# Kernel tuning notes

Hardware: AMD Instinct MI355X
Metric: run time of the kernel (lower is better)

## Reference

```python
"""Hybrid bidirectional encoder layer (Hymba-style parallel head groups) applied to two request batches with shared weights.

Inputs:  x_prompt (BATCH, SEQ, D_MODEL), x_sample (DEC_BATCH, DEC_SEQ, D_MODEL), per-layer weights stacked on a leading DEPTH axis.
Outputs: (y_prompt (BATCH, SEQ, D_MODEL), y_sample (DEC_BATCH, DEC_SEQ, D_MODEL)).

Per layer:
  h = RMSNorm(x); one combined input projection -> [q_A | k_A | v_A | q_B | k_B | v_B]
  mixer A: LongNet mixture of dilated sliding-window attentions, (window, dilation) in (128,1),(512,4),(2048,16),
           keys at offsets +-d, +-2d, ... up to window/2 on each side plus self, taken by stride; the three results are
           merged with weights proportional to their softmax denominators. QK-norm, ALiBi on true distance.
  mixer B: banded grouped-query attention, |t-s| <= 128, learned per-head sink logit, QK-norm, ALiBi.
  each mixer output is RMS-normalised, concatenated and passed through one output projection; residual add.
  channel mixer: RMSNorm -> up-projection (gate|value) -> centred depthwise conv (width 3) -> SiLU(gate)*value -> down; residual add.
"""
import jax, jax.numpy as jnp
from jax import lax
import numpy as np

D_MODEL = 1024
BATCH = 1
SEQ = 16384
DEPTH = 1
DEC_BATCH = 16
DEC_SEQ = 2048

HEAD_DIM = 64
N_HEADS_A = 8
N_HEADS_B = 8
N_KV_B = 2
WIDTH_A = N_HEADS_A * HEAD_DIM
WIDTH_B = N_HEADS_B * HEAD_DIM
KV_WIDTH_B = N_KV_B * HEAD_DIM
MIX_WIDTH = WIDTH_A + WIDTH_B
IN_WIDTH = 3 * WIDTH_A + WIDTH_B + 2 * KV_WIDTH_B
DILATED_CONFIGS = ((128, 1), (512, 4), (2048, 16))
WINDOW_B = 128
D_FF = 2816
CONV_WIDTH = 3
EPS = 1e-6
NEG_INF = -1e30


def alibi_slopes():
    n = N_HEADS_A + N_HEADS_B
    h = np.arange(1, n + 1, dtype=np.float32)
    s = np.exp2(-8.0 * h / n).astype(np.float32)
    return jnp.asarray(s[N_HEADS_B:]), jnp.asarray(s[:N_HEADS_B])


def rms_norm(x, g):
    xf = x.astype(jnp.float32)
    y = xf * lax.rsqrt(jnp.mean(xf * xf, axis=-1, keepdims=True) + EPS)
    return (y * g.astype(jnp.float32)).astype(x.dtype)


def banded_attention(q, k, v, key_valid, radius, dist_scale, slopes, sink=None):
    """Bidirectional banded attention with |offset| <= radius, computed in blocks of size radius.
    q: (N, L, G, R, dh); k, v: (N, L, G, dh); key_valid: (N, L) bool; slopes: (G, R);
    dist_scale converts offsets to true token distance for ALiBi; sink: (G, R) or None.
    Returns out (N, L, G, R, dh) float32 and log-denominator lse (N, L, G, R) float32."""
    n, L, G, R, dh = q.shape
    blk = radius
    nb = -(-L // blk)
    pad = nb * blk - L
    q = jnp.pad(q, ((0, 0), (0, pad), (0, 0), (0, 0), (0, 0)))
    kv_pad = ((0, 0), (blk, pad + blk), (0, 0), (0, 0))
    k = jnp.pad(k, kv_pad)
    v = jnp.pad(v, kv_pad)
    valid = jnp.pad(key_valid, ((0, 0), (blk, pad + blk)))

    def windows(a):
        a = a.reshape((n, nb + 2, blk) + a.shape[2:])
        return jnp.concatenate([a[:, :-2], a[:, 1:-1], a[:, 2:]], axis=2)

    kw, vw, mw = windows(k), windows(v), windows(valid)
    qb = q.reshape(n, nb, blk, G, R, dh)
    s = jnp.einsum('nbqgrd,nbkgd->nbgrqk', qb, kw).astype(jnp.float32) * (dh ** -0.5)
    rel = jnp.arange(3 * blk)[None, :] - blk - jnp.arange(blk)[:, None]
    dist = jnp.abs(rel).astype(jnp.float32) * dist_scale
    s = s - slopes.astype(jnp.float32)[:, :, None, None] * dist
    allowed = (jnp.abs(rel) <= radius)[None, None, None, None] & mw[:, :, None, None, None, :]
    s = jnp.where(allowed, s, NEG_INF)
    m = jnp.max(s, axis=-1)
    if sink is not None:
        sk = sink.astype(jnp.float32)[None, None, :, :, None]
        m = jnp.maximum(m, sk)
    p = jnp.exp(s - m[..., None])
    denom = jnp.sum(p, axis=-1)
    if sink is not None:
        denom = denom + jnp.exp(sk - m)
    o = jnp.einsum('nbgrqk,nbkgd->nbqgrd', p.astype(v.dtype), vw).astype(jnp.float32)
    denom_t = jnp.transpose(denom, (0, 1, 4, 2, 3))
    m_t = jnp.transpose(m, (0, 1, 4, 2, 3))
    o = o / denom_t[..., None]
    lse = m_t + jnp.log(denom_t)
    o = o.reshape(n, nb * blk, G, R, dh)[:, :L]
    lse = lse.reshape(n, nb * blk, G, R)[:, :L]
    return o, lse


def dilated_attention(q, k, v, slopes):
    """Mixture of dilated sliding windows. q, k, v: (B, S, H, dh); slopes: (H,). Returns (B, S, H, dh) float32."""
    b, S, H, dh = q.shape
    outs, lses = [], []
    for window, d in DILATED_CONFIGS:
        radius = window // (2 * d)
        Sd = -(-S // d) * d
        pad = ((0, 0), (0, Sd - S), (0, 0), (0, 0))

        def split(a):
            a = a.reshape((b, Sd // d, d) + a.shape[2:])
            a = jnp.swapaxes(a, 1, 2)
            return a.reshape((b * d, Sd // d) + a.shape[3:])

        def merge(a):
            a = a.reshape((b, d, Sd // d) + a.shape[2:])
            a = jnp.swapaxes(a, 1, 2)
            return a.reshape((b, Sd) + a.shape[3:])[:, :S]

        valid = jnp.broadcast_to(jnp.arange(Sd) < S, (b, Sd))
        qs = split(jnp.pad(q, pad))[:, :, :, None]
        ks = split(jnp.pad(k, pad))
        vs = split(jnp.pad(v, pad))
        o, lse = banded_attention(qs, ks, vs, split(valid), radius, float(d), slopes[:, None])
        outs.append(merge(o[:, :, :, 0]))
        lses.append(merge(lse[:, :, :, 0]))
    w = jax.nn.softmax(jnp.stack(lses, axis=0), axis=0)
    return jnp.sum(w[..., None] * jnp.stack(outs, axis=0), axis=0)


def encoder_layer(x, norm1, w_in, q_norm_a, k_norm_a, q_norm_b, k_norm_b, sink_b,
                  out_norm_a, out_norm_b, w_out, norm2, w_up, conv_w, conv_b, w_down):
    b, S, _ = x.shape
    slopes_a, slopes_b = alibi_slopes()
    h = rms_norm(x, norm1)
    proj = h @ w_in
    cuts = [WIDTH_A, 2 * WIDTH_A, 3 * WIDTH_A, 3 * WIDTH_A + WIDTH_B, 3 * WIDTH_A + WIDTH_B + KV_WIDTH_B]
    qa, ka, va, qb, kb, vb = jnp.split(proj, cuts, axis=-1)

    qa = rms_norm(qa.reshape(b, S, N_HEADS_A, HEAD_DIM), q_norm_a)
    ka = rms_norm(ka.reshape(b, S, N_HEADS_A, HEAD_DIM), k_norm_a)
    va = va.reshape(b, S, N_HEADS_A, HEAD_DIM)
    ya = dilated_attention(qa, ka, va, slopes_a).astype(x.dtype).reshape(b, S, WIDTH_A)

    rep = N_HEADS_B // N_KV_B
    qb = rms_norm(qb.reshape(b, S, N_KV_B, rep, HEAD_DIM), q_norm_b)
    kb = rms_norm(kb.reshape(b, S, N_KV_B, HEAD_DIM), k_norm_b)
    vb = vb.reshape(b, S, N_KV_B, HEAD_DIM)
    valid = jnp.ones((b, S), dtype=bool)
    yb, _ = banded_attention(qb, kb, vb, valid, WINDOW_B, 1.0,
                             slopes_b.reshape(N_KV_B, rep), sink_b.reshape(N_KV_B, rep))
    yb = yb.astype(x.dtype).reshape(b, S, WIDTH_B)

    y = jnp.concatenate([rms_norm(ya, out_norm_a), rms_norm(yb, out_norm_b)], axis=-1)
    x = x + y @ w_out

    u = rms_norm(x, norm2) @ w_up
    half = CONV_WIDTH // 2
    up = jnp.pad(u, ((0, 0), (half, half), (0, 0)))
    c = conv_b
    for j in range(CONV_WIDTH):
        c = c + up[:, j:j + S] * conv_w[j]
    gate, val = jnp.split(c, 2, axis=-1)
    return x + (jax.nn.silu(gate) * val) @ w_down


def setup_inputs(seed: int = 0) -> dict:
    key = jax.random.key(seed)
    ks = jax.random.split(key, 20)
    f32 = jnp.float32

    def nrm(k, shape, scale):
        return jax.random.normal(k, shape, f32) * scale

    def gain(k, shape):
        return 1.0 + 0.02 * jax.random.normal(k, shape, f32)

    return {
        'x_prompt': nrm(ks[0], (BATCH, SEQ, D_MODEL), 1.0),
        'x_sample': nrm(ks[1], (DEC_BATCH, DEC_SEQ, D_MODEL), 1.0),
        'norm1': gain(ks[2], (DEPTH, D_MODEL)),
        'w_in': nrm(ks[3], (DEPTH, D_MODEL, IN_WIDTH), D_MODEL ** -0.5),
        'q_norm_a': gain(ks[4], (DEPTH, HEAD_DIM)),
        'k_norm_a': gain(ks[5], (DEPTH, HEAD_DIM)),
        'q_norm_b': gain(ks[6], (DEPTH, HEAD_DIM)),
        'k_norm_b': gain(ks[7], (DEPTH, HEAD_DIM)),
        'sink_b': nrm(ks[8], (DEPTH, N_HEADS_B), 0.1),
        'out_norm_a': gain(ks[9], (DEPTH, WIDTH_A)),
        'out_norm_b': gain(ks[10], (DEPTH, WIDTH_B)),
        'w_out': nrm(ks[11], (DEPTH, MIX_WIDTH, D_MODEL), MIX_WIDTH ** -0.5),
        'norm2': gain(ks[12], (DEPTH, D_MODEL)),
        'w_up': nrm(ks[13], (DEPTH, D_MODEL, 2 * D_FF), D_MODEL ** -0.5),
        'conv_w': nrm(ks[14], (DEPTH, CONV_WIDTH, 2 * D_FF), CONV_WIDTH ** -0.5),
        'conv_b': nrm(ks[15], (DEPTH, 2 * D_FF), 0.02),
        'w_down': nrm(ks[16], (DEPTH, D_FF, D_MODEL), D_FF ** -0.5),
    }


def reference(x_prompt, x_sample, norm1, w_in, q_norm_a, k_norm_a, q_norm_b, k_norm_b, sink_b,
              out_norm_a, out_norm_b, w_out, norm2, w_up, conv_w, conv_b, w_down):
    y_prompt = x_prompt
    y_sample = x_sample
    for l in range(DEPTH):
        layer_args = (norm1[l], w_in[l], q_norm_a[l], k_norm_a[l], q_norm_b[l], k_norm_b[l], sink_b[l],
                      out_norm_a[l], out_norm_b[l], w_out[l], norm2[l], w_up[l], conv_w[l], conv_b[l], w_down[l])
        y_prompt = encoder_layer(y_prompt, *layer_args)
        y_sample = encoder_layer(y_sample, *layer_args)
    return (y_prompt, y_sample)
```

## Files before the change

kernel.hip:

```cpp
#include <hip/hip_runtime.h>
#include <hip/hip_cooperative_groups.h>
#include <cstdio>
#include <cstdint>
namespace cg = cooperative_groups;
namespace pg8 {
#define PG8_LAS __attribute__((address_space(3)))
typedef unsigned short bf16_t;
typedef short bf16x8 __attribute__((ext_vector_type(8)));
typedef float f32x4 __attribute__((ext_vector_type(4)));
typedef unsigned u32x4 __attribute__((ext_vector_type(4)));
constexpr int BM = 256, BK = 64, HALF = 128, HTB = HALF * BK * 2  , STAGE_BYTES = 8 * HTB, NXCD = 8, WGM = 8;

__host__ __device__ __forceinline__ int lds_byte(int r, int c) { const int st = (r >> 4) * 2 + (c >> 5), rr = r & 15, cc = c & 31, ob = rr * 64 + cc * 2; return st * 1024 + (ob ^ (((ob >> 9) & 1) << 5)); }
__host__ __device__ __forceinline__ void stage_rc(int b, int& R, int& C) { const int st = b / 1024, sb = b % 1024, swz = sb ^ (((sb >> 9) & 1) << 5); R = (st >> 1) * 16 + swz / 64; C = (st & 1) * 32 + (swz % 64) / 2; }
__host__ __device__ __forceinline__ int perm32(int rho) { const int n = rho >> 4, i = rho & 15; return 8 * (i >> 2) + 4 * n + (i & 3); }

struct Unit { int pm, pn; };
struct Gemm { const bf16_t* A; const bf16_t* Bt; int M, N, K; int a_tile_rows; };

struct StaticOrder {
    int nM, nN, nwg, G, c;
    __host__ __device__ void init(int M, int N, int G_, int c_) { nM = M / BM; nN = N / BM; nwg = nM * nN; G = G_; c = c_; }
    __host__ __device__ bool next(int i, Unit& u) const {
        const long L = (long)i * G + c; if (L >= nwg) return false;
        int wgid = (int)L; { const int q = nwg / NXCD, r = nwg % NXCD, xcd = wgid % NXCD, off = wgid / NXCD; wgid = (xcd < r ? xcd * (q + 1) : r * (q + 1) + (xcd - r) * q) + off; }
        const int nig = WGM * nN, gid = wgid / nig, fm = gid * WGM, gsz = (nM - fm) < WGM ? (nM - fm) : WGM;
        u.pm = fm + ((wgid % nig) % gsz); u.pn = (wgid % nig) / gsz; return true;
    }
    __device__ __forceinline__ void a_ready(const Unit&) const {}
    __device__ __forceinline__ void done(const Unit&) const {}
};

__device__ __forceinline__ unsigned cvt_pk_bf16(float lo, float hi) { unsigned r; asm volatile("v_cvt_pk_bf16_f32 %0, %1, %2" : "=v"(r) : "v"(lo), "v"(hi)); return r; }
typedef float f32x2 __attribute__((ext_vector_type(2))); typedef __bf16 bf16x2_t __attribute__((ext_vector_type(2)));
__device__ __forceinline__ unsigned cvtpk(float lo, float hi) { f32x2 v = {lo, hi}; bf16x2_t b = __builtin_convertvector(v, bf16x2_t); return __builtin_bit_cast(unsigned, b); }
constexpr int MTOK = 49152, MPROMPT = 16384, DMODEL = 1024, DFF_ = 2816;
__device__ __forceinline__ u32x4 pack8(const f32x4 a, const f32x4 b) { u32x4 w; w.x = cvtpk(a[0], a[1]); w.y = cvtpk(a[2], a[3]); w.z = cvtpk(b[0], b[1]); w.w = cvtpk(b[2], b[3]); return w; }

struct EpiProj {
    static constexpr bool PERM = true, AFTER_DRAIN = false;
    bf16_t* O; int ldc;
    __device__ __forceinline__ void operator()(f32x4 (&acc)[2][2][4][2], const Unit& u, int wr, int wc, int fr, int fq, int wid, int lane) const {
        const int row0 = u.pm * BM + wr * 64 + fr, col0 = u.pn * BM + wc * 32 + 8 * fq;
#pragma unroll
        for (int ai = 0; ai < 2; ++ai)
#pragma unroll
            for (int m = 0; m < 4; ++m) { bf16_t* rowp = O + (size_t)(row0 + ai * HALF + m * 16) * ldc + col0;
#pragma unroll
                for (int bj = 0; bj < 2; ++bj) *(u32x4*)(rowp + bj * HALF) = pack8(acc[ai][bj][m][0], acc[ai][bj][m][1]); }
    }
};
struct EpiOut {
    static constexpr bool PERM = true, AFTER_DRAIN = false;
    const float* xp; const float* xs; float* out; bf16_t* xb; float* ssq;
    __device__ __forceinline__ void operator()(f32x4 (&acc)[2][2][4][2], const Unit& u, int wr, int wc, int fr, int fq, int wid, int lane) const {
        const int col0 = u.pn * BM + wc * 32 + 8 * fq;
#pragma unroll
        for (int ai = 0; ai < 2; ++ai)
#pragma unroll
            for (int m = 0; m < 4; ++m) { const int gr = u.pm * BM + ai * HALF + wr * 64 + m * 16 + fr;
                const float* xr = (gr < MPROMPT ? xp + (size_t)gr * DMODEL : xs + (size_t)(gr - MPROMPT) * DMODEL) + col0;
                float s = 0.f;
#pragma unroll
                for (int bj = 0; bj < 2; ++bj) { f32x4 a = *(const f32x4*)(xr + bj * HALF), b = *(const f32x4*)(xr + bj * HALF + 4);
                    a += acc[ai][bj][m][0]; b += acc[ai][bj][m][1];
                    s += (a[0] * a[0] + a[1] * a[1]) + (a[2] * a[2] + a[3] * a[3]) + (b[0] * b[0] + b[1] * b[1]) + (b[2] * b[2] + b[3] * b[3]);
                    float* o = out + (size_t)gr * DMODEL + col0 + bj * HALF; *(f32x4*)o = a; *(f32x4*)(o + 4) = b;
                    *(u32x4*)(xb + (size_t)gr * DMODEL + col0 + bj * HALF) = pack8(a, b); }
                s += __shfl_xor(s, 16); s += __shfl_xor(s, 32);
                if (fq == 0) unsafeAtomicAdd(ssq + gr, s);
                asm volatile("" ::: "memory"); }
    }
};
struct EpiDown {
    static constexpr bool PERM = true, AFTER_DRAIN = false;
    float* out;
    __device__ __forceinline__ void operator()(f32x4 (&acc)[2][2][4][2], const Unit& u, int wr, int wc, int fr, int fq, int wid, int lane) const {
        const int col0 = u.pn * BM + wc * 32 + 8 * fq;
#pragma unroll
        for (int ai = 0; ai < 2; ++ai)
#pragma unroll
            for (int m = 0; m < 4; ++m) { const int gr = u.pm * BM + ai * HALF + wr * 64 + m * 16 + fr;
                float* o = out + (size_t)gr * DMODEL + col0;
#pragma unroll
                for (int bj = 0; bj < 2; ++bj) { f32x4 a = *(const f32x4*)(o + bj * HALF), b = *(const f32x4*)(o + bj * HALF + 4);
                    a += acc[ai][bj][m][0]; b += acc[ai][bj][m][1]; *(f32x4*)(o + bj * HALF) = a; *(f32x4*)(o + bj * HALF + 4) = b; }
                asm volatile("" ::: "memory"); }
    }
};
__device__ __forceinline__ bool seq_first(int gr) { return gr == 0 || (gr >= MPROMPT && (gr & 2047) == 0); }
__device__ __forceinline__ bool seq_last(int gr) { return gr >= MPROMPT - 1 && (gr & 2047) == 2047; }
struct EpiUp {
    static constexpr bool PERM = true, AFTER_DRAIN = false;
    bf16_t* H; const float* ssq; const float* cw; const float* cb; PG8_LAS float* xch;
    __device__ __forceinline__ void operator()(f32x4 (&acc)[2][2][4][2], const Unit& u, int wr, int wc, int fr, int fq, int wid, int lane) const {
        const int lr0 = wr * 64 + fr, gr0 = 254 * u.pm - 1 + lr0;
#pragma unroll
        for (int ai = 0; ai < 2; ++ai)
#pragma unroll
            for (int m = 0; m < 4; ++m) { int gr = gr0 + ai * HALF + m * 16; gr = gr < 0 ? 0 : (gr > MTOK - 1 ? MTOK - 1 : gr);
                const float rs = __builtin_amdgcn_rsqf(ssq[gr] * (1.0f / DMODEL) + 1e-6f);
#pragma unroll
                for (int bj = 0; bj < 2; ++bj)
#pragma unroll
                    for (int n = 0; n < 2; ++n) acc[ai][bj][m][n] *= rs; }
#pragma unroll
        for (int ai = 0; ai < 2; ++ai) {
            if (fr == 0) { PG8_LAS float* p = xch + ((wid * 2 + ai) * 2 + 0) * 64 + 8 * fq;
#pragma unroll
                for (int bj = 0; bj < 2; ++bj)
#pragma unroll
                    for (int n = 0; n < 2; ++n) *(PG8_LAS f32x4*)(p + bj * 32 + 4 * n) = acc[ai][bj][0][n]; }
            if (fr == 15) { PG8_LAS float* p = xch + ((wid * 2 + ai) * 2 + 1) * 64 + 8 * fq;
#pragma unroll
                for (int bj = 0; bj < 2; ++bj)
#pragma unroll
                    for (int n = 0; n < 2; ++n) *(PG8_LAS f32x4*)(p + bj * 32 + 4 * n) = acc[ai][bj][3][n]; }
        }
        asm volatile("s_waitcnt lgkmcnt(0)" ::: "memory"); __builtin_amdgcn_s_barrier(); asm volatile("" ::: "memory");
        const int ow = (1 - wr) * 4 + wc;
        const int srcP = ((lane & 48) | ((fr + 15) & 15)) * 4, srcN = ((lane & 48) | ((fr + 1) & 15)) * 4;
        const int ch0 = 128 * u.pn + 32 * wc + 8 * fq;
#pragma unroll
        for (int n = 0; n < 2; ++n) {
            f32x4 w0[2], w1[2], w2[2], bb[2];
#pragma unroll
            for (int bj = 0; bj < 2; ++bj) { const int ch = ch0 + 4 * n + bj * DFF_;
                w0[bj] = *(const f32x4*)(cw + ch); w1[bj] = *(const f32x4*)(cw + 2 * DFF_ + ch); w2[bj] = *(const f32x4*)(cw + 4 * DFF_ + ch); bb[bj] = *(const f32x4*)(cb + ch); }
#pragma unroll
            for (int ai = 0; ai < 2; ++ai) {
                const int aiT = wr == 1 ? ai : ai - 1, aiB = wr == 0 ? ai : ai + 1;
#pragma unroll
                for (int m = 0; m < 4; ++m) {
                    const int lr = lr0 + ai * HALF + m * 16, gr = gr0 + ai * HALF + m * 16;
                    const bool first = seq_first(gr), last = seq_last(gr);
                    f32x4 c[2];
#pragma unroll
                    for (int bj = 0; bj < 2; ++bj) {
                        const f32x4 cur = acc[ai][bj][m][n];
                        f32x4 pv, nx;
#pragma unroll
                        for (int e = 0; e < 4; ++e) {
                            const float sP = (m > 0 && fr == 15) ? acc[ai][bj][m > 0 ? m - 1 : 0][n][e] : cur[e];
                            const float sN = (m < 3 && fr == 0) ? acc[ai][bj][m < 3 ? m + 1 : 3][n][e] : cur[e];
                            pv[e] = __builtin_bit_cast(float, __builtin_amdgcn_ds_bpermute(srcP, __builtin_bit_cast(int, sP)));
                            nx[e] = __builtin_bit_cast(float, __builtin_amdgcn_ds_bpermute(srcN, __builtin_bit_cast(int, sN))); }
                        if (m == 0) { const f32x4 top = (aiT >= 0) ? *(const PG8_LAS f32x4*)(xch + ((ow * 2 + (aiT < 0 ? 0 : aiT)) * 2 + 1) * 64 + 8 * fq + bj * 32 + 4 * n) : (f32x4){0.f, 0.f, 0.f, 0.f}; if (fr == 0) pv = top; }
                        if (m == 3) { const f32x4 bot = (aiB <= 1) ? *(const PG8_LAS f32x4*)(xch + ((ow * 2 + (aiB > 1 ? 1 : aiB)) * 2 + 0) * 64 + 8 * fq + bj * 32 + 4 * n) : (f32x4){0.f, 0.f, 0.f, 0.f}; if (fr == 15) nx = bot; }
                        if (first) pv = (f32x4){0.f, 0.f, 0.f, 0.f};
                        if (last) nx = (f32x4){0.f, 0.f, 0.f, 0.f};
                        c[bj] = bb[bj] + w0[bj] * pv + w1[bj] * cur + w2[bj] * nx;
                    }
                    f32x4 hv;
#pragma unroll
                    for (int e = 0; e < 4; ++e) { const float g = c[0][e]; hv[e] = g * __builtin_amdgcn_rcpf(1.0f + __builtin_amdgcn_exp2f(-1.4426950408889634f * g)) * c[1][e]; }
                    f32x2 pk; pk.x = __builtin_bit_cast(float, cvtpk(hv[0], hv[1])); pk.y = __builtin_bit_cast(float, cvtpk(hv[2], hv[3]));
                    if (lr >= 1 && lr <= 254 && gr < MTOK) *(f32x2*)(H + (size_t)gr * DFF_ + ch0 + 4 * n) = pk;
                    asm volatile("" ::: "memory");
                }
            }
        }
    }
};
template <class Epi, class Sched, bool ALIGN_EPI = false, bool SP2 = false>
__device__ __forceinline__ void gemm_phase(PG8_LAS unsigned char* lds, const Gemm g, const Sched& S, const Epi& E) {
    const int tid = threadIdx.x, wid = __builtin_amdgcn_readfirstlane(tid >> 6), lane = tid & 63, wr = wid >> 2, wc = wid & 3, fr = lane & 15, fq = lane >> 4;
    const int K = g.K, nt = K / BK;
    unsigned voffA[2], voffB[2];
#pragma unroll
    for (int i = 0; i < 2; ++i) { int R, C; stage_rc(tid * 16 + i * 8192, R, C); const int Rb = Epi::PERM ? ((R & ~31) + perm32(R & 31)) : R;
        voffA[i] = (unsigned)(R * K + C) * 2u; voffB[i] = (unsigned)(Rb * K + C) * 2u; }
    const size_t kstep = (size_t)(BK * 2);
    const size_t hstep = (size_t)HALF * K * 2;
    const size_t tstep = 2 * hstep; const size_t tstepA = (size_t)g.a_tile_rows * K * 2;
    const unsigned ldsw = (unsigned)wid * 1024u;
    const int aoff = lds_byte(wr * 64 + fr, fq * 8), boff = lds_byte(wc * 32 + fr, fq * 8);
#define PG8_SA(b, h) (((b) * 2 + (h)) * HTB)
#define PG8_SB(b, h) ((4 + (b) * 2 + (h)) * HTB)
#define PG8_STAGE(bufoff, gbase, voff) do { _Pragma("unroll") for (int _i = 0; _i < 2; ++_i) \
        __builtin_amdgcn_global_load_lds((const unsigned*)((const char*)(gbase) + (voff)[_i]), (PG8_LAS unsigned*)(lds + (bufoff) + ldsw + _i * 8192), 16, 0, 0); } while (0)
#define PG8_LDA(dst, b, h) do { _Pragma("unroll") for (int m = 0; m < 4; ++m) _Pragma("unroll") for (int k = 0; k < 2; ++k) dst[m][k] = *(const PG8_LAS bf16x8*)(lds + PG8_SA(b, h) + aoff + m * 2048 + k * 1024); } while (0)
#define PG8_LDB(dst, b, h) do { _Pragma("unroll") for (int n = 0; n < 2; ++n) _Pragma("unroll") for (int k = 0; k < 2; ++k) dst[n][k] = *(const PG8_LAS bf16x8*)(lds + PG8_SB(b, h) + boff + n * 2048 + k * 1024); } while (0)
#define PG8_MMA(ai, bj, At, Bt) do { __builtin_amdgcn_s_setprio(1); _Pragma("unroll") for (int m = 0; m < 4; ++m) _Pragma("unroll") for (int n = 0; n < 2; ++n) _Pragma("unroll") for (int k = 0; k < 2; ++k) \
        acc[ai][bj][m][n] = __builtin_amdgcn_mfma_f32_16x16x32_bf16(Bt[n][k], At[m][k], acc[ai][bj][m][n], 0, 0, 0); __builtin_amdgcn_s_setprio(0); } while (0)
#define PG8_WAIT_V(n) asm volatile("s_waitcnt vmcnt(" #n ")" ::: "memory")
#define PG8_WAIT_L(n) asm volatile("s_waitcnt lgkmcnt(" #n ")" ::: "memory")
#define PG8_BAR __builtin_amdgcn_s_barrier()
#define PG8_SCHED __builtin_amdgcn_sched_barrier(0)
    Unit cur, nxt; int ui = 0;
    if (!S.next(0, cur)) return;
    f32x4 acc[2][2][4][2];
#pragma unroll
    for (int a = 0; a < 2; ++a)
#pragma unroll
        for (int b = 0; b < 2; ++b)
#pragma unroll
            for (int m = 0; m < 4; ++m)
#pragma unroll
                for (int n = 0; n < 2; ++n) acc[a][b][m][n] = (f32x4){0.f, 0.f, 0.f, 0.f};
    bf16x8 At[4][2], B0[2][2], B1[2][2];
    const char* cA = (const char*)g.A + (size_t)cur.pm * tstepA; const char* cB = (const char*)g.Bt + (size_t)cur.pn * tstep;
    S.a_ready(cur);
    if constexpr (SP2) {
        PG8_STAGE(PG8_SB(0, 0), cB, voffB); PG8_STAGE(PG8_SB(0, 1), cB + hstep, voffB); PG8_STAGE(PG8_SA(0, 0), cA, voffA); PG8_STAGE(PG8_SA(0, 1), cA + hstep, voffA);
        if (wr == 1) PG8_BAR;
        PG8_WAIT_V(2); PG8_BAR;
        PG8_STAGE(PG8_SB(1, 0), cB + kstep, voffB); PG8_STAGE(PG8_SA(1, 0), cA + kstep, voffA); PG8_STAGE(PG8_SB(1, 1), cB + hstep + kstep, voffB);
        PG8_WAIT_V(6); PG8_BAR;
    } else {
        PG8_STAGE(PG8_SB(0, 0), cB, voffB); PG8_STAGE(PG8_SA(0, 0), cA, voffA); PG8_STAGE(PG8_SB(0, 1), cB + hstep, voffB); PG8_STAGE(PG8_SA(0, 1), cA + hstep, voffA);
        if (wr == 1) PG8_BAR;
        PG8_WAIT_V(4); PG8_BAR;
        PG8_STAGE(PG8_SB(1, 0), cB + kstep, voffB); PG8_STAGE(PG8_SA(1, 0), cA + kstep, voffA); PG8_STAGE(PG8_SB(1, 1), cB + hstep + kstep, voffB);
        PG8_WAIT_V(6); PG8_BAR;
    }
    for (;;) {
        const bool has_next = S.next(ui + 1, nxt);
        const char* nA = has_next ? (const char*)g.A + (size_t)nxt.pm * tstepA : cA; const char* nB = has_next ? (const char*)g.Bt + (size_t)nxt.pn * tstep : cB;
        for (int t = 0; t < nt; t += 2) {
            const bool last = (t == nt - 2);
            const char* a1 = cA + (size_t)(t + 1) * kstep;
            const char* a2 = last ? nA : cA + (size_t)(t + 2) * kstep; const char* b2 = last ? nB : cB + (size_t)(t + 2) * kstep;
            const char* a3 = a2 + kstep; const char* b3 = b2 + kstep;
            if (last && has_next) S.a_ready(nxt);
            if constexpr (SP2) {
            PG8_LDB(B0, 0, 0); PG8_LDB(B1, 0, 1); PG8_SCHED; PG8_LDA(At, 0, 0); PG8_STAGE(PG8_SA(1, 1), a1 + hstep, voffA);
            PG8_WAIT_V(8); PG8_WAIT_L(0); PG8_BAR; PG8_MMA(0, 0, At, B0); PG8_MMA(0, 1, At, B1); PG8_BAR; PG8_SCHED;
            PG8_LDA(At, 0, 1); PG8_STAGE(PG8_SB(0, 0), b2, voffB); PG8_STAGE(PG8_SB(0, 1), b2 + hstep, voffB); PG8_STAGE(PG8_SA(0, 0), a2, voffA);
            PG8_WAIT_V(8); PG8_WAIT_L(0); PG8_BAR; PG8_MMA(1, 0, At, B0); PG8_MMA(1, 1, At, B1); PG8_BAR; PG8_SCHED;
            PG8_LDB(B0, 1, 0); PG8_LDB(B1, 1, 1); PG8_SCHED; PG8_LDA(At, 1, 0); PG8_STAGE(PG8_SA(0, 1), a2 + hstep, voffA);
            PG8_WAIT_V(8); PG8_WAIT_L(0); PG8_BAR; PG8_MMA(0, 0, At, B0); PG8_MMA(0, 1, At, B1); PG8_BAR; PG8_SCHED;
            PG8_LDA(At, 1, 1); PG8_STAGE(PG8_SB(1, 0), b3, voffB); PG8_STAGE(PG8_SB(1, 1), b3 + hstep, voffB); PG8_STAGE(PG8_SA(1, 0), a3, voffA);
            PG8_WAIT_V(8); PG8_WAIT_L(0); PG8_BAR; PG8_MMA(1, 0, At, B0); PG8_MMA(1, 1, At, B1); PG8_BAR; PG8_SCHED;
            } else {
            PG8_LDB(B0, 0, 0); PG8_SCHED; PG8_LDA(At, 0, 0); PG8_STAGE(PG8_SA(1, 1), a1 + hstep, voffA);
            PG8_WAIT_L(8); PG8_BAR; PG8_WAIT_L(0); PG8_MMA(0, 0, At, B0); PG8_BAR; PG8_SCHED;
            PG8_LDB(B1, 0, 1); PG8_STAGE(PG8_SB(0, 0), b2, voffB);
            PG8_BAR; PG8_WAIT_L(0); PG8_MMA(0, 1, At, B1); PG8_BAR;
            PG8_LDA(At, 0, 1); PG8_STAGE(PG8_SA(0, 0), a2, voffA);
            PG8_BAR; PG8_WAIT_L(0); PG8_MMA(1, 0, At, B0); PG8_BAR; PG8_SCHED;
            PG8_STAGE(PG8_SB(0, 1), b2 + hstep, voffB);
            PG8_WAIT_V(6); PG8_BAR; PG8_MMA(1, 1, At, B1); PG8_BAR;
            PG8_LDB(B0, 1, 0); PG8_SCHED; PG8_LDA(At, 1, 0); PG8_STAGE(PG8_SA(0, 1), a2 + hstep, voffA);
            PG8_WAIT_L(8); PG8_BAR; PG8_WAIT_L(0); PG8_MMA(0, 0, At, B0); PG8_BAR; PG8_SCHED;
            PG8_LDB(B1, 1, 1); PG8_STAGE(PG8_SB(1, 0), b3, voffB);
            PG8_BAR; PG8_WAIT_L(0); PG8_MMA(0, 1, At, B1); PG8_BAR;
            PG8_LDA(At, 1, 1); PG8_STAGE(PG8_SA(1, 0), a3, voffA);
            PG8_BAR; PG8_WAIT_L(0); PG8_MMA(1, 0, At, B0); PG8_BAR; PG8_SCHED;
            PG8_STAGE(PG8_SB(1, 1), b3 + hstep, voffB);
            PG8_WAIT_V(6); PG8_BAR; PG8_MMA(1, 1, At, B1); PG8_BAR;
            }
        }
        if constexpr (ALIGN_EPI) { if (wr == 0) PG8_BAR; }
        if constexpr (!Epi::AFTER_DRAIN) { E(acc, cur, wr, wc, fr, fq, wid, lane); S.done(cur); }
        if (!has_next) break;
#pragma unroll
        for (int a = 0; a < 2; ++a)
#pragma unroll
            for (int b = 0; b < 2; ++b)
#pragma unroll
                for (int m = 0; m < 4; ++m)
#pragma unroll
                    for (int n = 0; n < 2; ++n) acc[a][b][m][n] = (f32x4){0.f, 0.f, 0.f, 0.f};
        cur = nxt; cA = nA; cB = nB; ++ui;
        if constexpr (ALIGN_EPI) { if (wr == 1) PG8_BAR; }
    }
    PG8_WAIT_V(0);
    if constexpr (!ALIGN_EPI) { if (wr == 0) PG8_BAR; }
    PG8_BAR;
    if constexpr (Epi::AFTER_DRAIN) { E.fused(acc, cur, wr, wc, fr, fq, lds, wid, lane); S.done(cur); }
#undef PG8_SA
#undef PG8_SB
#undef PG8_STAGE
#undef PG8_LDA
#undef PG8_LDB
#undef PG8_MMA
#undef PG8_WAIT_V
#undef PG8_WAIT_L
#undef PG8_BAR
#undef PG8_SCHED
}
}
#ifndef PG8_SP2
#define PG8_SP2 true
#endif
#ifndef PG8_ALIGN
#define PG8_ALIGN true
#endif

constexpr int NWAVES = 8;
constexpr int DM = 1024, M = 49152, MP = 16384, INW = 2304, DFF = 2816, UPW = 5632;
constexpr int QA_OFF = 0, KA_OFF = 512, VA_OFF = 1024, QB_OFF = 1536, KB_OFF = 2048, VB_OFF = 2176;
constexpr int UP_TILES_M = 194;
constexpr float EPS = 1e-6f, LOG2E = 1.4426950408889634f;

constexpr size_t MiB = 1u << 20;
constexpr size_t WS_SSQ = 0;
constexpr size_t WS_BAR = 1 * MiB;
constexpr size_t WS_WIN = 2 * MiB, WS_WOUT = 7 * MiB, WS_WUP = 9 * MiB, WS_WDN = 20 * MiB;
constexpr size_t WS_XN = 32 * MiB;
constexpr size_t WS_PROJ = 130 * MiB;
constexpr size_t WS_OA = 346 * MiB;
constexpr size_t WS_H = 226 * MiB;
constexpr size_t WS_LA = 490 * MiB;
constexpr size_t WS_END = 496 * MiB;
static_assert(WS_XN + (size_t)(M + 256) * DM * 2 <= WS_PROJ && WS_PROJ + (size_t)M * INW * 2 <= WS_OA && WS_OA + 3 * (size_t)M * 512 * 2 <= WS_LA && WS_H + (size_t)M * DFF * 2 <= WS_LA && WS_PROJ + (size_t)M * DM * 2 <= WS_H, "d_ws map");

constexpr int RING_BYTES = 131072, XCH_OFF = RING_BYTES, MISC_OFF = XCH_OFF + 8192, LDS_BYTES = 147456;

#define LAS __attribute__((address_space(3)))
typedef unsigned short bf16;
typedef unsigned v4u __attribute__((ext_vector_type(4)));
typedef float f32x4 __attribute__((ext_vector_type(4)));
typedef float f32x16 __attribute__((ext_vector_type(16)));
typedef short bf16x8 __attribute__((ext_vector_type(8)));
typedef short s16x4 __attribute__((ext_vector_type(4)));
using pg8::cvtpk;
__device__ __forceinline__ float bf_lo(unsigned w) { return __uint_as_float(w << 16); }
__device__ __forceinline__ float bf_hi(unsigned w) { return __uint_as_float(w & 0xffff0000u); }
__device__ __forceinline__ float wave_sum(float v) {
#pragma unroll
    for (int o = 1; o < 64; o <<= 1) v += __shfl_xor(v, o);
    return v;
}
__device__ __forceinline__ float wave_max(float v) {
#pragma unroll
    for (int o = 1; o < 64; o <<= 1) v = fmaxf(v, __shfl_xor(v, o));
    return v;
}

#define GAS __attribute__((address_space(1)))
#define RLX_AGENT __ATOMIC_RELAXED, __HIP_MEMORY_SCOPE_AGENT
#define XB_TMO      128
#define XB_XCNT(j)  (256  + 64 * (j))
#define XB_XSUB(j)  (1280 + 64 * (j))
#define XB_XGEN(j)  (2304 + 64 * (j))
#define XB_TOP      3328
#define XB_TOPGEN   3392
#define XCD_BAR_WORDS 3456
#define XB_SPIN_CAP (1u << 18)

__device__ __forceinline__ unsigned xb_ld(unsigned* p)              { return __hip_atomic_load(p, __ATOMIC_RELAXED, __HIP_MEMORY_SCOPE_AGENT); }
__device__ __forceinline__ unsigned xb_add(unsigned* p, unsigned v) { return __hip_atomic_fetch_add(p, v, __ATOMIC_RELAXED, __HIP_MEMORY_SCOPE_AGENT); }
__device__ __forceinline__ unsigned xb_xcc_id() { return (unsigned)__builtin_amdgcn_s_getreg((3 << 11) | 20) & 0xFu; }
#define XB_SPIN(cond, bar) do { unsigned _sp = 0; while (cond) { __builtin_amdgcn_s_sleep(1); \
    if ((++_sp & 255u) == 0u) { if (xb_ld(&(bar)[XB_TMO])) break; if (_sp > XB_SPIN_CAP) { atomicAdd(&(bar)[XB_TMO], 1u); break; } } } } while (0)

struct XcdBarrier {
    unsigned* bar; unsigned x;
    volatile LAS unsigned* st;
};

__device__ __forceinline__ XcdBarrier xcd_barrier_post(unsigned* bar, volatile LAS unsigned* st) {
    XcdBarrier b; b.bar = bar; b.x = xb_xcc_id(); b.st = st;
    if (threadIdx.x == 0) (void)xb_add(&bar[XB_XCNT(b.x)], 1u);
    return b;
}
__device__ __forceinline__ void xcd_barrier_complete(unsigned* bar, unsigned x, unsigned& nloc, unsigned& nx) {
    const unsigned G = gridDim.x * gridDim.y * gridDim.z;
    unsigned sum, cnt, mine, sp = 0u;
    for (;;) {
        sum = 0u; cnt = 0u; mine = 0u;
#pragma unroll
        for (unsigned j = 0; j < 16; ++j) { const unsigned c = xb_ld(&bar[XB_XCNT(j)]); sum += c; cnt += (c > 0u) ? 1u : 0u; mine = (j == x) ? c : mine; }
        if (sum == G) break;
        __builtin_amdgcn_s_sleep(1);
        if ((++sp & 255u) == 0u) { if (xb_ld(&bar[XB_TMO])) break; if (sp > XB_SPIN_CAP) { atomicAdd(&bar[XB_TMO], 1u); break; } }
    }
    nloc = mine > 0u ? mine : 1u; nx = cnt > 0u ? cnt : 1u;
}

__device__ __forceinline__ void xcd_barrier(const XcdBarrier& b) {
    asm volatile("s_waitcnt vmcnt(0)" ::: "memory");
    __syncthreads();
    if (threadIdx.x == 0) {
        unsigned* bar = b.bar;
        __builtin_amdgcn_s_waitcnt(0);
        unsigned nloc = b.st[0], nx = b.st[1];
        if (nloc == 0u) { xcd_barrier_complete(bar, b.x, nloc, nx); b.st[0] = nloc; b.st[1] = nx; }
        const unsigned old = xb_add(&bar[XB_XSUB(b.x)], 1u);
        const unsigned gen = old / nloc;
        if (old + 1u == (gen + 1u) * nloc) {
            __builtin_amdgcn_fence(__ATOMIC_RELEASE, "agent");
            asm volatile("s_waitcnt vmcnt(0)" ::: "memory");
            const unsigned og = xb_add(&bar[XB_TOP], 1u);
            const unsigned tg = og / nx;
            if (og + 1u == (tg + 1u) * nx) xb_add(&bar[XB_TOPGEN], 1u);
            else XB_SPIN(xb_ld(&bar[XB_TOPGEN]) == tg, bar);
            __builtin_amdgcn_fence(__ATOMIC_ACQUIRE, "agent");
            xb_add(&bar[XB_XGEN(b.x)], 1u);
            asm volatile("s_waitcnt vmcnt(0)" ::: "memory");
        } else {
            XB_SPIN(xb_ld(&bar[XB_XGEN(b.x)]) == gen, bar);
            __builtin_amdgcn_fence(__ATOMIC_ACQUIRE, "agent");
            asm volatile("s_waitcnt vmcnt(0)" ::: "memory");
        }
    }
    __syncthreads();
}

template <int MAP  >
__device__ __forceinline__ void p0_transpose_item(const float* W, int K, int N, bf16* WT, const float* kgain, LAS float* scr, int item, int lane) {
    const int nblk = N / 32, kb = item / nblk, nb = item % nblk, k0 = 64 * kb, n0 = 32 * nb;
#pragma unroll 8
    for (int i = 0; i < 32; ++i) { const int kk = 2 * i + (lane >> 5); float v = W[(size_t)(k0 + kk) * N + n0 + (lane & 31)]; if (kgain) v *= kgain[k0 + kk]; scr[kk * 33 + (lane & 31)] = v; }
    asm volatile("s_waitcnt lgkmcnt(0)" ::: "memory");
    const int c = lane & 7;
    int r0 = n0;
    if (MAP == 1) r0 = n0 < DFF ? ((n0 >> 7) * 256 + (n0 & 127)) : ((((n0 - DFF) >> 7) * 256) + 128 + ((n0 - DFF) & 127));
#pragma unroll
    for (int j = 0; j < 4; ++j) { const int n = (lane >> 3) + 8 * j; const LAS float* s = scr + (8 * c) * 33 + n;
        v4u o; o.x = cvtpk(s[0 * 33], s[1 * 33]); o.y = cvtpk(s[2 * 33], s[3 * 33]); o.z = cvtpk(s[4 * 33], s[5 * 33]); o.w = cvtpk(s[6 * 33], s[7 * 33]);
        *(v4u*)(WT + (size_t)(r0 + n) * K + k0 + 8 * c) = o; }
    asm volatile("s_waitcnt lgkmcnt(0)" ::: "memory");
}
__device__ __forceinline__ void rms_row_to_bf16(const float* xrow, const float* g, bf16* orow, int lane) {
    const f32x4* xr = (const f32x4*)xrow + lane; const f32x4* gr = (const f32x4*)g + lane;
    f32x4 v[4]; float s = 0.f;
#pragma unroll
    for (int j = 0; j < 4; ++j) { v[j] = xr[64 * j]; s += (v[j].x * v[j].x + v[j].y * v[j].y) + (v[j].z * v[j].z + v[j].w * v[j].w); }
    const float rstd = __builtin_amdgcn_rsqf(wave_sum(s) * (1.f / DM) + EPS);
    unsigned long long* o8 = (unsigned long long*)orow + lane;
#pragma unroll
    for (int j = 0; j < 4; ++j) { const f32x4 gg = gr[64 * j]; o8[64 * j] = (unsigned long long)cvtpk(v[j].x * rstd * gg.x, v[j].y * rstd * gg.y) | ((unsigned long long)cvtpk(v[j].z * rstd * gg.z, v[j].w * rstd * gg.w) << 32); }
}

__device__ __forceinline__ void rms_rows4_to_bf16(const float* xrow, const float* g, bf16* orow, int lane) {
    f32x4 v[4][4]; float s[4];
#pragma unroll
    for (int k = 0; k < 4; ++k)
#pragma unroll
        for (int j = 0; j < 4; ++j) v[k][j] = ((const f32x4*)(xrow + (size_t)k * DM) + lane)[64 * j];
    f32x4 gg[4];
#pragma unroll
    for (int j = 0; j < 4; ++j) gg[j] = ((const f32x4*)g + lane)[64 * j];
#pragma unroll
    for (int k = 0; k < 4; ++k) { s[k] = 0.f;
#pragma unroll
        for (int j = 0; j < 4; ++j) s[k] += (v[k][j].x * v[k][j].x + v[k][j].y * v[k][j].y) + (v[k][j].z * v[k][j].z + v[k][j].w * v[k][j].w); }
#pragma unroll
    for (int o = 1; o < 64; o <<= 1) {
#pragma unroll
        for (int k = 0; k < 4; ++k) s[k] += __shfl_xor(s[k], o); }
#pragma unroll
    for (int k = 0; k < 4; ++k) { const float rstd = __builtin_amdgcn_rsqf(s[k] * (1.f / DM) + EPS);
        unsigned long long* o8 = (unsigned long long*)(orow + (size_t)k * DM) + lane;
#pragma unroll
        for (int j = 0; j < 4; ++j) o8[64 * j] = (unsigned long long)cvtpk(v[k][j].x * rstd * gg[j].x, v[k][j].y * rstd * gg[j].y) | ((unsigned long long)cvtpk(v[k][j].z * rstd * gg[j].z, v[k][j].w * rstd * gg[j].w) << 32); }
}

template <int NKEYS, int NTHR>
__device__ __forceinline__ void stage_kv(LAS unsigned char* Kl, LAS unsigned char* Vl, const bf16* proj, int kcol, int vcol, int tok0, int dshift, int kidx0, int Ls, const float* gk, int t) {
    constexpr int NIT = NKEYS * 8 / NTHR;
    const int c = t & 7;
    const f32x4 g0 = *(const f32x4*)(gk + 8 * c), g1 = *(const f32x4*)(gk + 8 * c + 4);
    v4u kr[NIT], vr[NIT];
#pragma unroll
    for (int it = 0; it < NIT; ++it) { const int rho = (it * NTHR + t) >> 3, kidx = kidx0 + rho; const bool ok = (unsigned)kidx < (unsigned)Ls;
        const bf16* rowp = proj + (size_t)(tok0 + ((ok ? kidx : 0) << dshift)) * INW + 8 * c;
        kr[it] = *(const v4u*)(rowp + kcol); vr[it] = *(const v4u*)(rowp + vcol);
        if (!ok) { kr[it] = (v4u){0u, 0u, 0u, 0u}; vr[it] = (v4u){0u, 0u, 0u, 0u}; } }
#pragma unroll
    for (int it = 0; it < NIT; ++it) { const int rho = (it * NTHR + t) >> 3;
        float f[8] = {bf_lo(kr[it].x), bf_hi(kr[it].x), bf_lo(kr[it].y), bf_hi(kr[it].y), bf_lo(kr[it].z), bf_hi(kr[it].z), bf_lo(kr[it].w), bf_hi(kr[it].w)};
        float ss = (f[0] * f[0] + f[1] * f[1]) + (f[2] * f[2] + f[3] * f[3]) + (f[4] * f[4] + f[5] * f[5]) + (f[6] * f[6] + f[7] * f[7]);
        ss += __shfl_xor(ss, 1); ss += __shfl_xor(ss, 2); ss += __shfl_xor(ss, 4);
        const float rs = __builtin_amdgcn_rsqf(ss * (1.f / 64.f) + EPS);
        v4u o; o.x = cvtpk(f[0] * rs * g0.x, f[1] * rs * g0.y); o.y = cvtpk(f[2] * rs * g0.z, f[3] * rs * g0.w); o.z = cvtpk(f[4] * rs * g1.x, f[5] * rs * g1.y); o.w = cvtpk(f[6] * rs * g1.z, f[7] * rs * g1.w);
        *(LAS v4u*)(Kl + rho * 128 + 16 * (c ^ ((rho >> 1) & 7))) = o;
        *(LAS v4u*)(Vl + (c >> 2) * (NKEYS * 64) + rho * 64 + (c & 3) * 16) = vr[it]; }
}
__device__ __forceinline__ void load_q(bf16x8 (&qf)[4], const bf16* qrow  , const float* gq, int lane) {
    const int hi = lane >> 5;
    v4u raw[4]; float ss = 0.f;
#pragma unroll
    for (int d0 = 0; d0 < 4; ++d0) { raw[d0] = *(const v4u*)(qrow + 16 * d0 + 8 * hi);
        const float a0 = bf_lo(raw[d0].x), a1 = bf_hi(raw[d0].x), a2 = bf_lo(raw[d0].y), a3 = bf_hi(raw[d0].y), a4 = bf_lo(raw[d0].z), a5 = bf_hi(raw[d0].z), a6 = bf_lo(raw[d0].w), a7 = bf_hi(raw[d0].w);
        ss += (a0 * a0 + a1 * a1) + (a2 * a2 + a3 * a3) + (a4 * a4 + a5 * a5) + (a6 * a6 + a7 * a7); }
    ss += __shfl_xor(ss, 32);
    const float rs = __builtin_amdgcn_rsqf(ss * (1.f / 64.f) + EPS) * (0.125f * LOG2E);
#pragma unroll
    for (int d0 = 0; d0 < 4; ++d0) { const f32x4 g0 = *(const f32x4*)(gq + 16 * d0 + 8 * hi), g1 = *(const f32x4*)(gq + 16 * d0 + 8 * hi + 4);
        v4u o; o.x = cvtpk(bf_lo(raw[d0].x) * rs * g0.x, bf_hi(raw[d0].x) * rs * g0.y); o.y = cvtpk(bf_lo(raw[d0].y) * rs * g0.z, bf_hi(raw[d0].y) * rs * g0.w);
        o.z = cvtpk(bf_lo(raw[d0].z) * rs * g1.x, bf_hi(raw[d0].z) * rs * g1.y); o.w = cvtpk(bf_lo(raw[d0].w) * rs * g1.z, bf_hi(raw[d0].w) * rs * g1.w);
        qf[d0] = __builtin_bit_cast(bf16x8, o); }
}
typedef short v4i16_t __attribute__((ext_vector_type(4)));
__device__ __forceinline__ s16x4 vtr(const LAS unsigned char* p) { return __builtin_bit_cast(s16x4, __builtin_amdgcn_ds_read_tr16_b64_v4i16((LAS v4i16_t*)p)); }
template <int NT, int R>
__device__ __forceinline__ void attn_task(const LAS unsigned char* Kl, const LAS unsigned char* Vl, int vhs, int row0, int kidx_t0, int Ls, const bf16x8 (&qf)[4], float slope2, float negM, f32x16 (&o)[2], float& l, int lane) {
    const int q = lane & 31, hi = lane >> 5;
    const int vlane = (4 * hi + ((lane & 15) >> 2)) * 64 + (16 * ((lane >> 4) & 1) + 4 * (lane & 3)) * 2;
#pragma unroll 1
    for (int j = 0; j < NT; ++j) {
        const int rb = row0 + 32 * j, krow = rb + q, sw = (krow >> 1) & 7;
        const LAS unsigned char* kp = Kl + krow * 128;
        f32x16 s = {0.f, 0.f, 0.f, 0.f, 0.f, 0.f, 0.f, 0.f, 0.f, 0.f, 0.f, 0.f, 0.f, 0.f, 0.f, 0.f};
#pragma unroll
        for (int d0 = 0; d0 < 4; ++d0) { const bf16x8 kf = *(const LAS bf16x8*)(kp + 16 * ((2 * d0 + hi) ^ sw)); s = __builtin_amdgcn_mfma_f32_32x32x16_bf16(kf, qf[d0], s, 0, 0, 0); }
        float pr[16];
#pragma unroll
        for (int r = 0; r < 16; ++r) { const int cr = (r & 3) + 8 * (r >> 2) + 4 * hi, rel = 32 * j + cr - R - q, kidx = kidx_t0 + 32 * j + cr;
            const int arel = rel < 0 ? -rel : rel;
            const float t = s[r] - slope2 * (float)arel + negM;
            const bool ok = (arel <= R) && ((unsigned)kidx < (unsigned)Ls);
            const float p = ok ? __builtin_amdgcn_exp2f(t) : 0.f; l += p; pr[r] = p; }
        v4u w0, w1; w0.x = cvtpk(pr[0], pr[1]); w0.y = cvtpk(pr[2], pr[3]); w0.z = cvtpk(pr[4], pr[5]); w0.w = cvtpk(pr[6], pr[7]);
        w1.x = cvtpk(pr[8], pr[9]); w1.y = cvtpk(pr[10], pr[11]); w1.z = cvtpk(pr[12], pr[13]); w1.w = cvtpk(pr[14], pr[15]);
        const bf16x8 pa0 = __builtin_bit_cast(bf16x8, w0), pa1 = __builtin_bit_cast(bf16x8, w1);
        const LAS unsigned char* vp = Vl + rb * 64 + vlane;
#pragma unroll
        for (int dh = 0; dh < 2; ++dh)
#pragma unroll
            for (int s2 = 0; s2 < 2; ++s2) { const LAS unsigned char* vq = vp + dh * vhs + s2 * 16 * 64; const s16x4 lo = vtr(vq), h4 = vtr(vq + 8 * 64);
                const bf16x8 vf = (bf16x8){lo[0], lo[1], lo[2], lo[3], h4[0], h4[1], h4[2], h4[3]};
                o[dh] = __builtin_amdgcn_mfma_f32_32x32x16_bf16(s2 ? pa1 : pa0, vf, o[dh], 0, 0, 0); }
    }
}
__device__ __forceinline__ void store_partial(const f32x16 (&o)[2], float l, bf16* OB, float* LB, int tokq0, int dshift, int h, int lane) {
    const int hi = lane >> 5, d = lane & 31;
    l += __shfl_xor(l, 32);
    if (hi == 0) LB[(size_t)(tokq0 + (d << dshift)) * 8 + h] = l;
#pragma unroll
    for (int r = 0; r < 16; ++r) { const int qq = (r & 3) + 8 * (r >> 2) + 4 * hi; bf16* p = OB + (size_t)(tokq0 + (qq << dshift)) * 512 + h * 64 + d;
        p[0] = (bf16)(cvtpk(o[0][r], 0.f) & 0xffffu); p[32] = (bf16)(cvtpk(o[1][r], 0.f) & 0xffffu); }
}

struct Args { const float* in[17]; float* out; unsigned char* ws; };
__global__ void __launch_bounds__(NWAVES * 64, 2) fwd_megakernel(Args args) {
    extern __shared__ __attribute__((aligned(16))) unsigned char lds_raw[];
    cg::grid_group grid = cg::this_grid();
    LAS unsigned char* lds = (LAS unsigned char*)lds_raw;
    const int tid = threadIdx.x, lane = tid & 63, wave = __builtin_amdgcn_readfirstlane(tid >> 6);
    const int G = gridDim.x, bx = blockIdx.x;
    if (tid < 2) ((LAS unsigned*)(lds + MISC_OFF))[tid] = 0u;
    unsigned char* ws = args.ws;
    const float* xp = args.in[0]; const float* xs = args.in[1]; const float* norm1 = args.in[2]; const float* w_in = args.in[3];
    const float* qna = args.in[4]; const float* kna = args.in[5]; const float* qnb = args.in[6]; const float* knb = args.in[7]; const float* sinkb = args.in[8];
    const float* ona = args.in[9]; const float* onb = args.in[10]; const float* w_out = args.in[11]; const float* norm2 = args.in[12]; const float* w_up = args.in[13];
    const float* conv_w = args.in[14]; const float* conv_b = args.in[15]; const float* w_down = args.in[16];
    float* out = args.out;
    float* SSQ = (float*)(ws + WS_SSQ);
    bf16* WIN = (bf16*)(ws + WS_WIN); bf16* WOUT = (bf16*)(ws + WS_WOUT); bf16* WUP = (bf16*)(ws + WS_WUP); bf16* WDN = (bf16*)(ws + WS_WDN);
    bf16* XN = (bf16*)(ws + WS_XN) + DM;
    bf16* PROJ = (bf16*)(ws + WS_PROJ); bf16* Y = (bf16*)(ws + WS_PROJ);
    bf16* OA = (bf16*)(ws + WS_OA); bf16* OB = (bf16*)(ws + WS_XN) + DM; bf16* HB = (bf16*)(ws + WS_H);
    float* LA = (float*)(ws + WS_LA); float* LBp = LA + 3 * (size_t)M * 8;
    const int gw = bx * NWAVES + wave, NGW = G * NWAVES;

    {
        LAS float* scr = (LAS float*)(lds + wave * 16384);
        constexpr int I_IN = (DM / 64) * (INW / 32), I_OUT = (DM / 64) * (DM / 32), I_UP = (DM / 64) * (UPW / 32), I_DN = (DFF / 64) * (DM / 32);
        for (int it = gw; it < I_IN + I_OUT + I_UP + I_DN; it += NGW) {
            int r = it;
            if (r < I_IN) { p0_transpose_item<0>(w_in, DM, INW, WIN, nullptr, scr, r, lane); continue; } r -= I_IN;
            if (r < I_OUT) { p0_transpose_item<0>(w_out, DM, DM, WOUT, nullptr, scr, r, lane); continue; } r -= I_OUT;
            if (r < I_UP) { p0_transpose_item<1>(w_up, DM, UPW, WUP, norm2, scr, r, lane); continue; } r -= I_UP;
            p0_transpose_item<0>(w_down, DFF, DM, WDN, nullptr, scr, r, lane);
        }
        for (int m = gw * 4; m < M; m += NGW * 4) rms_rows4_to_bf16(m < MP ? xp + (size_t)m * DM : xs + (size_t)(m - MP) * DM, norm1, XN + (size_t)m * DM, lane);
        if (bx == 0) for (int i = tid; i < XCD_BAR_WORDS; i += 512) ((unsigned*)(ws + WS_BAR))[i] = 0u;
        for (int i = bx * 512 + tid; i < M; i += G * 512) SSQ[i] = 0.f;
    }
    grid.sync();
    XcdBarrier bar = xcd_barrier_post((unsigned*)(ws + WS_BAR), (volatile LAS unsigned*)(lds + MISC_OFF));

    {
        pg8::Gemm g{XN, WIN, M, INW, DM, 256}; pg8::StaticOrder S; S.init(M, INW, G, bx);
        pg8::EpiProj E{PROJ, INW};
        pg8::gemm_phase<pg8::EpiProj, pg8::StaticOrder, PG8_ALIGN, PG8_SP2>(lds, g, S, E);
    }
    xcd_barrier(bar);

    {
        const float gqa = fabsf(qna[lane]), gka = fabsf(kna[lane]);
        const float negMa = -8.0f * wave_max(gqa) * wave_max(gka) * LOG2E;
        const int half = wave >> 2, w4 = wave & 3, th = tid & 255;
        LAS unsigned char* Kl = lds + half * 65536; LAS unsigned char* Vl = Kl + 32768;
        for (int u = bx; u < 4608; u += G) {
            const int su = 2 * u + half, c = su / 3072, rem = su % 3072, h = rem / 384, gch = rem % 384;
            const int dshift = 2 * c;
            int seq0, S, lc; if (gch < 128) { seq0 = 0; S = 16384; lc = gch; } else { seq0 = MP + 2048 * ((gch - 128) >> 4); S = 2048; lc = (gch - 128) & 15; }
            const int Ls = S >> dshift, nch = Ls >> 7, res = lc / nch, cc = lc % nch;
            const int tok0 = seq0 + res;
            __syncthreads();
            stage_kv<256, 256>(Kl, Vl, PROJ, KA_OFF + h * 64, VA_OFF + h * 64, tok0, dshift, 128 * cc - 64, Ls, kna, th);
            const int iq0 = 128 * cc + 32 * w4;
            bf16x8 qf[4];
            load_q(qf, PROJ + (size_t)(tok0 + ((iq0 + (lane & 31)) << dshift)) * INW + QA_OFF + h * 64, qna, lane);
            __syncthreads();
            f32x16 o[2]; float l = 0.f;
#pragma unroll
            for (int r = 0; r < 16; ++r) { o[0][r] = 0.f; o[1][r] = 0.f; }
            const float slope2 = exp2f(-0.5f * (float)(h + 9)) * (float)(1 << dshift) * LOG2E;
            attn_task<5, 64>(Kl, Vl, 256 * 64, 32 * w4, iq0 - 64, Ls, qf, slope2, negMa, o, l, lane);
            store_partial(o, l, OA + (size_t)c * M * 512, LA + (size_t)c * M * 8, tok0 + (iq0 << dshift), dshift, h, lane);
        }
        const float gqb = fabsf(qnb[lane]), gkb = fabsf(knb[lane]);
        const float negMb = -8.0f * wave_max(gqb) * wave_max(gkb) * LOG2E;
        LAS unsigned char* Kb = lds; LAS unsigned char* Vb = lds + 40960;
        for (int u = bx; u < 1536; u += G) {
            const int g2 = u / 768, cb = u % 768;
            int seq0, S, lcb; if (cb < 256) { seq0 = 0; S = 16384; lcb = cb; } else { seq0 = MP + 2048 * ((cb - 256) >> 5); S = 2048; lcb = (cb - 256) & 31; }
            __syncthreads();
            stage_kv<320, 512>(Kb, Vb, PROJ, KB_OFF + g2 * 64, VB_OFF + g2 * 64, seq0, 0, 64 * lcb - 128, S, knb, tid);
            const int hb = 4 * g2 + (wave >> 1), iq0 = 64 * lcb + 32 * (wave & 1);
            bf16x8 qf[4];
            load_q(qf, PROJ + (size_t)(seq0 + iq0 + (lane & 31)) * INW + QB_OFF + hb * 64, qnb, lane);
            __syncthreads();
            f32x16 o[2]; float l = 0.f;
#pragma unroll
            for (int r = 0; r < 16; ++r) { o[0][r] = 0.f; o[1][r] = 0.f; }
            const float slope2 = exp2f(-0.5f * (float)(hb + 1)) * LOG2E;
            attn_task<9, 128>(Kb, Vb, 320 * 64, 32 * (wave & 1), iq0 - 128, S, qf, slope2, negMb, o, l, lane);
            store_partial(o, l, OB, LBp, seq0 + iq0, 0, hb, lane);
        }
        xcd_barrier(bar);
        {
            const int hh = lane >> 3;
            const float sinkterm = __builtin_amdgcn_exp2f(sinkb[hh] * LOG2E + negMb);
            const f32x4 ga0 = *(const f32x4*)(ona + 8 * lane), ga1 = *(const f32x4*)(ona + 8 * lane + 4), gb0 = *(const f32x4*)(onb + 8 * lane), gb1 = *(const f32x4*)(onb + 8 * lane + 4);
            for (int m0 = gw * 4; m0 < M; m0 += NGW * 4) {
                v4u wa[4][3], wb[4]; float la[4], lb[4];
#pragma unroll
                for (int k = 0; k < 4; ++k) { const int m = m0 + k; la[k] = 0.f;
#pragma unroll
                    for (int c = 0; c < 3; ++c) { wa[k][c] = *(const v4u*)(OA + ((size_t)c * M + m) * 512 + 8 * lane); la[k] += LA[((size_t)c * M + m) * 8 + hh]; }
                    wb[k] = *(const v4u*)(OB + (size_t)m * 512 + 8 * lane); lb[k] = LBp[(size_t)m * 8 + hh] + sinkterm; }
                float ya[4][8], yb[4][8], sa[4], sb[4];
#pragma unroll
                for (int k = 0; k < 4; ++k) { const float ia = 1.0f / la[k], ib = 1.0f / lb[k];
                    ya[k][0] = (bf_lo(wa[k][0].x) + bf_lo(wa[k][1].x) + bf_lo(wa[k][2].x)) * ia; ya[k][1] = (bf_hi(wa[k][0].x) + bf_hi(wa[k][1].x) + bf_hi(wa[k][2].x)) * ia;
                    ya[k][2] = (bf_lo(wa[k][0].y) + bf_lo(wa[k][1].y) + bf_lo(wa[k][2].y)) * ia; ya[k][3] = (bf_hi(wa[k][0].y) + bf_hi(wa[k][1].y) + bf_hi(wa[k][2].y)) * ia;
                    ya[k][4] = (bf_lo(wa[k][0].z) + bf_lo(wa[k][1].z) + bf_lo(wa[k][2].z)) * ia; ya[k][5] = (bf_hi(wa[k][0].z) + bf_hi(wa[k][1].z) + bf_hi(wa[k][2].z)) * ia;
                    ya[k][6] = (bf_lo(wa[k][0].w) + bf_lo(wa[k][1].w) + bf_lo(wa[k][2].w)) * ia; ya[k][7] = (bf_hi(wa[k][0].w) + bf_hi(wa[k][1].w) + bf_hi(wa[k][2].w)) * ia;
                    yb[k][0] = bf_lo(wb[k].x) * ib; yb[k][1] = bf_hi(wb[k].x) * ib; yb[k][2] = bf_lo(wb[k].y) * ib; yb[k][3] = bf_hi(wb[k].y) * ib;
                    yb[k][4] = bf_lo(wb[k].z) * ib; yb[k][5] = bf_hi(wb[k].z) * ib; yb[k][6] = bf_lo(wb[k].w) * ib; yb[k][7] = bf_hi(wb[k].w) * ib;
                    sa[k] = 0.f; sb[k] = 0.f;
#pragma unroll
                    for (int i = 0; i < 8; ++i) { sa[k] += ya[k][i] * ya[k][i]; sb[k] += yb[k][i] * yb[k][i]; } }
#pragma unroll
                for (int o = 1; o < 64; o <<= 1) {
#pragma unroll
                    for (int k = 0; k < 4; ++k) { sa[k] += __shfl_xor(sa[k], o); sb[k] += __shfl_xor(sb[k], o); } }
#pragma unroll
                for (int k = 0; k < 4; ++k) { const int m = m0 + k;
                    const float ra = __builtin_amdgcn_rsqf(sa[k] * (1.f / 512.f) + EPS), rb = __builtin_amdgcn_rsqf(sb[k] * (1.f / 512.f) + EPS);
                    v4u oa, ob;
                    oa.x = cvtpk(ya[k][0] * ra * ga0.x, ya[k][1] * ra * ga0.y); oa.y = cvtpk(ya[k][2] * ra * ga0.z, ya[k][3] * ra * ga0.w); oa.z = cvtpk(ya[k][4] * ra * ga1.x, ya[k][5] * ra * ga1.y); oa.w = cvtpk(ya[k][6] * ra * ga1.z, ya[k][7] * ra * ga1.w);
                    ob.x = cvtpk(yb[k][0] * rb * gb0.x, yb[k][1] * rb * gb0.y); ob.y = cvtpk(yb[k][2] * rb * gb0.z, yb[k][3] * rb * gb0.w); ob.z = cvtpk(yb[k][4] * rb * gb1.x, yb[k][5] * rb * gb1.y); ob.w = cvtpk(yb[k][6] * rb * gb1.z, yb[k][7] * rb * gb1.w);
                    *(v4u*)(Y + (size_t)m * DM + 8 * lane) = oa; *(v4u*)(Y + (size_t)m * DM + 512 + 8 * lane) = ob; }
            }
        }
    }
    xcd_barrier(bar);

    {
        pg8::Gemm g{Y, WOUT, M, DM, DM, 256}; pg8::StaticOrder S; S.init(M, DM, G, bx);
        pg8::EpiOut E{xp, xs, out, XN, SSQ};
        pg8::gemm_phase<pg8::EpiOut, pg8::StaticOrder, PG8_ALIGN, PG8_SP2>(lds, g, S, E);
    }
    xcd_barrier(bar);

    {
        pg8::Gemm g{XN - DM, WUP, UP_TILES_M * 256, UPW, DM, 254}; pg8::StaticOrder S; S.init(UP_TILES_M * 256, UPW, G, bx);
        pg8::EpiUp E{HB, SSQ, conv_w, conv_b, (LAS float*)(lds + XCH_OFF)};
        pg8::gemm_phase<pg8::EpiUp, pg8::StaticOrder, true, PG8_SP2>(lds, g, S, E);
    }
    xcd_barrier(bar);

    {
        pg8::Gemm g{HB, WDN, M, DM, DFF, 256}; pg8::StaticOrder S; S.init(M, DM, G, bx);
        pg8::EpiDown E{out};
        pg8::gemm_phase<pg8::EpiDown, pg8::StaticOrder, PG8_ALIGN, PG8_SP2>(lds, g, S, E);
    }
}

extern "C" void kernel_launch(void* const* d_in, const int* in_sizes, int n_in, void* d_out, int out_size, void* d_ws, size_t ws_size, hipStream_t stream) {
    static int grid = 0;
    if (grid == 0) {
        if (n_in != 17 || out_size != M * DM || ws_size < WS_END) { fprintf(stderr, "kernel_launch: unexpected shapes (n_in %d out %d ws %zu)\n", n_in, out_size, ws_size); grid = -1; return; }
        int dev = 0, cus = 0, per_cu = 0;
        hipGetDevice(&dev); hipDeviceGetAttribute(&cus, hipDeviceAttributeMultiprocessorCount, dev);
        if (hipFuncSetAttribute((const void*)fwd_megakernel, hipFuncAttributeMaxDynamicSharedMemorySize, LDS_BYTES) != hipSuccess) { fprintf(stderr, "kernel_launch: hipFuncSetAttribute failed\n"); grid = -1; return; }
        if (hipOccupancyMaxActiveBlocksPerMultiprocessor(&per_cu, (const void*)fwd_megakernel, NWAVES * 64, LDS_BYTES) != hipSuccess || per_cu < 1) { fprintf(stderr, "kernel_launch: occupancy query says %d\n", per_cu); per_cu = 1; }
        (void)hipGetLastError();
        grid = cus;
        fprintf(stderr, "kernel_launch: grid %d (per_cu %d)\n", grid, per_cu);
    }
    if (grid < 0) return;
    Args a{};
    for (int i = 0; i < 17; ++i) a.in[i] = (const float*)d_in[i];
    a.out = (float*)d_out; a.ws = (unsigned char*)d_ws;
    void* kargs[] = {&a};
    hipError_t e = hipLaunchCooperativeKernel((const void*)fwd_megakernel, dim3(grid), dim3(NWAVES * 64), kargs, LDS_BYTES, stream);
    if (e != hipSuccess) fprintf(stderr, "kernel_launch: cooperative launch failed: %s\n", hipGetErrorString(e));
}
```

Before: 1.768 ms.

## Prefetch next attention tile into registers, specialise band/edge masks, drop fp32 residual write

After: 1.668 ms. -5.6%, faster.

```diff
diff --git a/kernel.hip b/kernel.hip
--- a/kernel.hip
+++ b/kernel.hip
@@ -52,7 +52,7 @@
 };
 struct EpiOut {
     static constexpr bool PERM = true, AFTER_DRAIN = false;
-    const float* xp; const float* xs; float* out; bf16_t* xb; float* ssq;
+    const float* xp; const float* xs; bf16_t* xb; float* ssq;
     __device__ __forceinline__ void operator()(f32x4 (&acc)[2][2][4][2], const Unit& u, int wr, int wc, int fr, int fq, int wid, int lane) const {
         const int col0 = u.pn * BM + wc * 32 + 8 * fq;
 #pragma unroll
@@ -65,7 +65,6 @@
                 for (int bj = 0; bj < 2; ++bj) { f32x4 a = *(const f32x4*)(xr + bj * HALF), b = *(const f32x4*)(xr + bj * HALF + 4);
                     a += acc[ai][bj][m][0]; b += acc[ai][bj][m][1];
                     s += (a[0] * a[0] + a[1] * a[1]) + (a[2] * a[2] + a[3] * a[3]) + (b[0] * b[0] + b[1] * b[1]) + (b[2] * b[2] + b[3] * b[3]);
-                    float* o = out + (size_t)gr * DMODEL + col0 + bj * HALF; *(f32x4*)o = a; *(f32x4*)(o + 4) = b;
                     *(u32x4*)(xb + (size_t)gr * DMODEL + col0 + bj * HALF) = pack8(a, b); }
                 s += __shfl_xor(s, 16); s += __shfl_xor(s, 32);
                 if (fq == 0) unsafeAtomicAdd(ssq + gr, s);
@@ -74,16 +73,18 @@
 };
 struct EpiDown {
     static constexpr bool PERM = true, AFTER_DRAIN = false;
-    float* out;
+    const bf16_t* xb; float* out;
     __device__ __forceinline__ void operator()(f32x4 (&acc)[2][2][4][2], const Unit& u, int wr, int wc, int fr, int fq, int wid, int lane) const {
         const int col0 = u.pn * BM + wc * 32 + 8 * fq;
 #pragma unroll
         for (int ai = 0; ai < 2; ++ai)
 #pragma unroll
             for (int m = 0; m < 4; ++m) { const int gr = u.pm * BM + ai * HALF + wr * 64 + m * 16 + fr;
-                float* o = out + (size_t)gr * DMODEL + col0;
-#pragma unroll
-                for (int bj = 0; bj < 2; ++bj) { f32x4 a = *(const f32x4*)(o + bj * HALF), b = *(const f32x4*)(o + bj * HALF + 4);
+                float* o = out + (size_t)gr * DMODEL + col0; const bf16_t* xr = xb + (size_t)gr * DMODEL + col0;
+#pragma unroll
+                for (int bj = 0; bj < 2; ++bj) { const u32x4 w = *(const u32x4*)(xr + bj * HALF);
+                    f32x4 a = {__uint_as_float(w.x << 16), __uint_as_float(w.x & 0xffff0000u), __uint_as_float(w.y << 16), __uint_as_float(w.y & 0xffff0000u)};
+                    f32x4 b = {__uint_as_float(w.z << 16), __uint_as_float(w.z & 0xffff0000u), __uint_as_float(w.w << 16), __uint_as_float(w.w & 0xffff0000u)};
                     a += acc[ai][bj][m][0]; b += acc[ai][bj][m][1]; *(f32x4*)(o + bj * HALF) = a; *(f32x4*)(o + bj * HALF + 4) = b; }
                 asm volatile("" ::: "memory"); }
     }
@@ -164,7 +165,8 @@
 };
 template <class Epi, class Sched, bool ALIGN_EPI = false, bool SP2 = false>
 __device__ __forceinline__ void gemm_phase(PG8_LAS unsigned char* lds, const Gemm g, const Sched& S, const Epi& E) {
-    const int tid = threadIdx.x, wid = __builtin_amdgcn_readfirstlane(tid >> 6), lane = tid & 63, wr = wid >> 2, wc = wid & 3, fr = lane & 15, fq = lane >> 4;
+    int tid_ = threadIdx.x; asm volatile("" : "+v"(tid_));
+    const int tid = tid_, wid = __builtin_amdgcn_readfirstlane(tid >> 6), lane = tid & 63, wr = wid >> 2, wc = wid & 3, fr = lane & 15, fq = lane >> 4;
     const int K = g.K, nt = K / BK;
     unsigned voffA[2], voffB[2];
 #pragma unroll
@@ -450,31 +452,36 @@
 }
 
 template <int NKEYS, int NTHR>
-__device__ __forceinline__ void stage_kv(LAS unsigned char* Kl, LAS unsigned char* Vl, const bf16* proj, int kcol, int vcol, int tok0, int dshift, int kidx0, int Ls, const float* gk, int t) {
+__device__ __forceinline__ void stage_load(v4u (&kr)[NKEYS * 8 / NTHR], v4u (&vr)[NKEYS * 8 / NTHR], const bf16* proj, int kcol, int vcol, int tok0, int dshift, int kidx0, int Ls, int t) {
     constexpr int NIT = NKEYS * 8 / NTHR;
     const int c = t & 7;
-    const f32x4 g0 = *(const f32x4*)(gk + 8 * c), g1 = *(const f32x4*)(gk + 8 * c + 4);
-    v4u kr[NIT], vr[NIT];
 #pragma unroll
     for (int it = 0; it < NIT; ++it) { const int rho = (it * NTHR + t) >> 3, kidx = kidx0 + rho; const bool ok = (unsigned)kidx < (unsigned)Ls;
         const bf16* rowp = proj + (size_t)(tok0 + ((ok ? kidx : 0) << dshift)) * INW + 8 * c;
-        kr[it] = *(const v4u*)(rowp + kcol); vr[it] = *(const v4u*)(rowp + vcol);
-        if (!ok) { kr[it] = (v4u){0u, 0u, 0u, 0u}; vr[it] = (v4u){0u, 0u, 0u, 0u}; } }
-#pragma unroll
-    for (int it = 0; it < NIT; ++it) { const int rho = (it * NTHR + t) >> 3;
+        kr[it] = *(const v4u*)(rowp + kcol); vr[it] = *(const v4u*)(rowp + vcol); }
+}
+template <int NKEYS, int NTHR>
+__device__ __forceinline__ void stage_write(const v4u (&kr)[NKEYS * 8 / NTHR], const v4u (&vr)[NKEYS * 8 / NTHR], LAS unsigned char* Kl, LAS unsigned char* Vl, int kidx0, int Ls, const f32x4 g0, const f32x4 g1, int t) {
+    constexpr int NIT = NKEYS * 8 / NTHR;
+    const int c = t & 7;
+#pragma unroll
+    for (int it = 0; it < NIT; ++it) { const int rho = (it * NTHR + t) >> 3; const bool ok = (unsigned)(kidx0 + rho) < (unsigned)Ls;
         float f[8] = {bf_lo(kr[it].x), bf_hi(kr[it].x), bf_lo(kr[it].y), bf_hi(kr[it].y), bf_lo(kr[it].z), bf_hi(kr[it].z), bf_lo(kr[it].w), bf_hi(kr[it].w)};
         float ss = (f[0] * f[0] + f[1] * f[1]) + (f[2] * f[2] + f[3] * f[3]) + (f[4] * f[4] + f[5] * f[5]) + (f[6] * f[6] + f[7] * f[7]);
         ss += __shfl_xor(ss, 1); ss += __shfl_xor(ss, 2); ss += __shfl_xor(ss, 4);
-        const float rs = __builtin_amdgcn_rsqf(ss * (1.f / 64.f) + EPS);
+        const float rs = ok ? __builtin_amdgcn_rsqf(ss * (1.f / 64.f) + EPS) : 0.f;
         v4u o; o.x = cvtpk(f[0] * rs * g0.x, f[1] * rs * g0.y); o.y = cvtpk(f[2] * rs * g0.z, f[3] * rs * g0.w); o.z = cvtpk(f[4] * rs * g1.x, f[5] * rs * g1.y); o.w = cvtpk(f[6] * rs * g1.z, f[7] * rs * g1.w);
         *(LAS v4u*)(Kl + rho * 128 + 16 * (c ^ ((rho >> 1) & 7))) = o;
-        *(LAS v4u*)(Vl + (c >> 2) * (NKEYS * 64) + rho * 64 + (c & 3) * 16) = vr[it]; }
-}
-__device__ __forceinline__ void load_q(bf16x8 (&qf)[4], const bf16* qrow  , const float* gq, int lane) {
-    const int hi = lane >> 5;
-    v4u raw[4]; float ss = 0.f;
-#pragma unroll
-    for (int d0 = 0; d0 < 4; ++d0) { raw[d0] = *(const v4u*)(qrow + 16 * d0 + 8 * hi);
+        *(LAS v4u*)(Vl + (c >> 2) * (NKEYS * 64) + rho * 64 + (c & 3) * 16) = ok ? vr[it] : (v4u){0u, 0u, 0u, 0u}; }
+}
+__device__ __forceinline__ void load_q_raw(v4u (&raw)[4], const bf16* qrow, int lane) {
+#pragma unroll
+    for (int d0 = 0; d0 < 4; ++d0) raw[d0] = *(const v4u*)(qrow + 16 * d0 + 8 * (lane >> 5));
+}
+__device__ __forceinline__ void norm_q(bf16x8 (&qf)[4], const v4u (&raw)[4], const float* gq, int lane) {
+    const int hi = lane >> 5; float ss = 0.f;
+#pragma unroll
+    for (int d0 = 0; d0 < 4; ++d0) {
         const float a0 = bf_lo(raw[d0].x), a1 = bf_hi(raw[d0].x), a2 = bf_lo(raw[d0].y), a3 = bf_hi(raw[d0].y), a4 = bf_lo(raw[d0].z), a5 = bf_hi(raw[d0].z), a6 = bf_lo(raw[d0].w), a7 = bf_hi(raw[d0].w);
         ss += (a0 * a0 + a1 * a1) + (a2 * a2 + a3 * a3) + (a4 * a4 + a5 * a5) + (a6 * a6 + a7 * a7); }
     ss += __shfl_xor(ss, 32);
@@ -487,35 +494,54 @@
 }
 typedef short v4i16_t __attribute__((ext_vector_type(4)));
 __device__ __forceinline__ s16x4 vtr(const LAS unsigned char* p) { return __builtin_bit_cast(s16x4, __builtin_amdgcn_ds_read_tr16_b64_v4i16((LAS v4i16_t*)p)); }
-template <int NT, int R>
+template <int R, bool BAND, bool EDGE>
+__device__ __forceinline__ void attn_tile(const bf16x8 (&kf)[4], const LAS unsigned char* vq0, int vhs, int j, int kidx_t0, int Ls, const bf16x8 (&qf)[4], float base, float nslope, float negM, f32x16 (&o)[2], float& l, int hi) {
+    f32x16 s = {0.f, 0.f, 0.f, 0.f, 0.f, 0.f, 0.f, 0.f, 0.f, 0.f, 0.f, 0.f, 0.f, 0.f, 0.f, 0.f};
+#pragma unroll
+    for (int d0 = 0; d0 < 4; ++d0) s = __builtin_amdgcn_mfma_f32_32x32x16_bf16(kf[d0], qf[d0], s, 0, 0, 0);
+    if (negM != 0.f) {
+#pragma unroll
+        for (int r = 0; r < 16; ++r) s[r] += negM; }
+    const float basej = base + (float)(32 * j);
+    float pr[16];
+#pragma unroll
+    for (int r = 0; r < 16; ++r) { const float relf = basej + (float)((r & 3) + 8 * (r >> 2));
+        float p = __builtin_amdgcn_exp2f(__builtin_fmaf(__builtin_fabsf(relf), nslope, s[r]));
+        if (BAND) p = (__builtin_fabsf(relf) <= (float)R) ? p : 0.f;
+        if (EDGE) { const int kidx = kidx_t0 + 32 * j + (r & 3) + 8 * (r >> 2) + 4 * hi; p = ((unsigned)kidx < (unsigned)Ls) ? p : 0.f; }
+        l += p; pr[r] = p; }
+    v4u w0, w1; w0.x = cvtpk(pr[0], pr[1]); w0.y = cvtpk(pr[2], pr[3]); w0.z = cvtpk(pr[4], pr[5]); w0.w = cvtpk(pr[6], pr[7]);
+    w1.x = cvtpk(pr[8], pr[9]); w1.y = cvtpk(pr[10], pr[11]); w1.z = cvtpk(pr[12], pr[13]); w1.w = cvtpk(pr[14], pr[15]);
+    const bf16x8 pa0 = __builtin_bit_cast(bf16x8, w0), pa1 = __builtin_bit_cast(bf16x8, w1);
+    const LAS unsigned char* vq = vq0 + j * 2048;
+#pragma unroll
+    for (int dh = 0; dh < 2; ++dh)
+#pragma unroll
+        for (int s2 = 0; s2 < 2; ++s2) { const s16x4 lo = vtr(vq + dh * vhs + s2 * 1024), h4 = vtr(vq + dh * vhs + s2 * 1024 + 512);
+            const bf16x8 vf = (bf16x8){lo[0], lo[1], lo[2], lo[3], h4[0], h4[1], h4[2], h4[3]};
+            o[dh] = __builtin_amdgcn_mfma_f32_32x32x16_bf16(s2 ? pa1 : pa0, vf, o[dh], 0, 0, 0); }
+}
+template <int NT, int R, bool EDGE>
 __device__ __forceinline__ void attn_task(const LAS unsigned char* Kl, const LAS unsigned char* Vl, int vhs, int row0, int kidx_t0, int Ls, const bf16x8 (&qf)[4], float slope2, float negM, f32x16 (&o)[2], float& l, int lane) {
     const int q = lane & 31, hi = lane >> 5;
-    const int vlane = (4 * hi + ((lane & 15) >> 2)) * 64 + (16 * ((lane >> 4) & 1) + 4 * (lane & 3)) * 2;
+    const LAS unsigned char* vp = Vl + row0 * 64 + (4 * hi + ((lane & 15) >> 2)) * 64 + (16 * ((lane >> 4) & 1) + 4 * (lane & 3)) * 2;
+    const int sw = (q >> 1) & 7;
+    const LAS unsigned char* kp0 = Kl + (row0 + q) * 128 + 16 * ((0 + hi) ^ sw); const LAS unsigned char* kp1 = Kl + (row0 + q) * 128 + 16 * ((2 + hi) ^ sw);
+    const LAS unsigned char* kp2 = Kl + (row0 + q) * 128 + 16 * ((4 + hi) ^ sw); const LAS unsigned char* kp3 = Kl + (row0 + q) * 128 + 16 * ((6 + hi) ^ sw);
+    float base = (float)(4 * hi - R - q); asm volatile("" : "+v"(base));
+    const float nslope = -slope2;
+#define LOADK(dst, jj) do { dst[0] = *(const LAS bf16x8*)(kp0 + (jj) * 4096); dst[1] = *(const LAS bf16x8*)(kp1 + (jj) * 4096); dst[2] = *(const LAS bf16x8*)(kp2 + (jj) * 4096); dst[3] = *(const LAS bf16x8*)(kp3 + (jj) * 4096); } while (0)
+    bf16x8 kf[4];
+    LOADK(kf, 0);
+    attn_tile<R, true, EDGE>(kf, vp, vhs, 0, kidx_t0, Ls, qf, base, nslope, negM, o, l, hi);
 #pragma unroll 1
-    for (int j = 0; j < NT; ++j) {
-        const int rb = row0 + 32 * j, krow = rb + q, sw = (krow >> 1) & 7;
-        const LAS unsigned char* kp = Kl + krow * 128;
-        f32x16 s = {0.f, 0.f, 0.f, 0.f, 0.f, 0.f, 0.f, 0.f, 0.f, 0.f, 0.f, 0.f, 0.f, 0.f, 0.f, 0.f};
-#pragma unroll
-        for (int d0 = 0; d0 < 4; ++d0) { const bf16x8 kf = *(const LAS bf16x8*)(kp + 16 * ((2 * d0 + hi) ^ sw)); s = __builtin_amdgcn_mfma_f32_32x32x16_bf16(kf, qf[d0], s, 0, 0, 0); }
-        float pr[16];
-#pragma unroll
-        for (int r = 0; r < 16; ++r) { const int cr = (r & 3) + 8 * (r >> 2) + 4 * hi, rel = 32 * j + cr - R - q, kidx = kidx_t0 + 32 * j + cr;
-            const int arel = rel < 0 ? -rel : rel;
-            const float t = s[r] - slope2 * (float)arel + negM;
-            const bool ok = (arel <= R) && ((unsigned)kidx < (unsigned)Ls);
-            const float p = ok ? __builtin_amdgcn_exp2f(t) : 0.f; l += p; pr[r] = p; }
-        v4u w0, w1; w0.x = cvtpk(pr[0], pr[1]); w0.y = cvtpk(pr[2], pr[3]); w0.z = cvtpk(pr[4], pr[5]); w0.w = cvtpk(pr[6], pr[7]);
-        w1.x = cvtpk(pr[8], pr[9]); w1.y = cvtpk(pr[10], pr[11]); w1.z = cvtpk(pr[12], pr[13]); w1.w = cvtpk(pr[14], pr[15]);
-        const bf16x8 pa0 = __builtin_bit_cast(bf16x8, w0), pa1 = __builtin_bit_cast(bf16x8, w1);
-        const LAS unsigned char* vp = Vl + rb * 64 + vlane;
-#pragma unroll
-        for (int dh = 0; dh < 2; ++dh)
-#pragma unroll
-            for (int s2 = 0; s2 < 2; ++s2) { const LAS unsigned char* vq = vp + dh * vhs + s2 * 16 * 64; const s16x4 lo = vtr(vq), h4 = vtr(vq + 8 * 64);
-                const bf16x8 vf = (bf16x8){lo[0], lo[1], lo[2], lo[3], h4[0], h4[1], h4[2], h4[3]};
-                o[dh] = __builtin_amdgcn_mfma_f32_32x32x16_bf16(s2 ? pa1 : pa0, vf, o[dh], 0, 0, 0); }
-    }
+    for (int j = 1; j < NT - 1; ++j) {
+        LOADK(kf, j);
+        attn_tile<R, false, EDGE>(kf, vp, vhs, j, kidx_t0, Ls, qf, base, nslope, negM, o, l, hi);
+    }
+    LOADK(kf, NT - 1);
+    attn_tile<R, true, EDGE>(kf, vp, vhs, NT - 1, kidx_t0, Ls, qf, base, nslope, negM, o, l, hi);
+#undef LOADK
 }
 __device__ __forceinline__ void store_partial(const f32x16 (&o)[2], float l, bf16* OB, float* LB, int tokq0, int dshift, int h, int lane) {
     const int hi = lane >> 5, d = lane & 31;
@@ -525,8 +551,51 @@
     for (int r = 0; r < 16; ++r) { const int qq = (r & 3) + 8 * (r >> 2) + 4 * hi; bf16* p = OB + (size_t)(tokq0 + (qq << dshift)) * 512 + h * 64 + d;
         p[0] = (bf16)(cvtpk(o[0][r], 0.f) & 0xffffu); p[32] = (bf16)(cvtpk(o[1][r], 0.f) & 0xffffu); }
 }
-
-struct Args { const float* in[17]; float* out; unsigned char* ws; };
+struct AUnit { int tok0, dshift, Ls, cc, h, c; };
+__device__ __forceinline__ AUnit decode_a(int su) {
+    AUnit a; const int sidx = su / 48, k = su % 48, blk = sidx >> 3; a.h = sidx & 7; a.c = 2 - (k >> 4); a.dshift = 2 * a.c; const int kk = k & 15;
+    int seq0, S, bis; if (blk < 8) { seq0 = 0; S = 16384; bis = blk; } else { seq0 = MP + 2048 * (blk - 8); S = 2048; bis = 0; }
+    a.Ls = S >> a.dshift; const int cpb = 16 >> a.dshift  , res = kk / cpb; a.cc = bis * cpb + kk % cpb; a.tok0 = seq0 + res; return a;
+}
+struct BUnit { int seq0, S, lcb, g2; };
+__device__ __forceinline__ BUnit decode_b(int u) {
+    BUnit b; b.g2 = u / 768; const int cb = u % 768;
+    if (cb < 256) { b.seq0 = 0; b.S = 16384; b.lcb = cb; } else { b.seq0 = MP + 2048 * ((cb - 256) >> 5); b.S = 2048; b.lcb = (cb - 256) & 31; } return b;
+}
+
+#define LDS_BAR() asm volatile("s_waitcnt lgkmcnt(0)\n\ts_barrier" ::: "memory")
+#define xp (args.in[0])
+#define xs (args.in[1])
+#define norm1 (args.in[2])
+#define w_in (args.in[3])
+#define qna (args.in[4])
+#define kna (args.in[5])
+#define qnb (args.in[6])
+#define knb (args.in[7])
+#define sinkb (args.in[8])
+#define ona (args.in[9])
+#define onb (args.in[10])
+#define w_out (args.in[11])
+#define norm2 (args.in[12])
+#define w_up (args.in[13])
+#define conv_w (args.in[14])
+#define conv_b (args.in[15])
+#define w_down (args.in[16])
+#define out (args.dout)
+#define SSQ ((float*)(args.ws + WS_SSQ))
+#define WIN ((bf16*)(args.ws + WS_WIN))
+#define WOUT ((bf16*)(args.ws + WS_WOUT))
+#define WUP ((bf16*)(args.ws + WS_WUP))
+#define WDN ((bf16*)(args.ws + WS_WDN))
+#define XN ((bf16*)(args.ws + WS_XN) + DM)
+#define PROJ ((bf16*)(args.ws + WS_PROJ))
+#define Y ((bf16*)(args.ws + WS_PROJ))
+#define OA ((bf16*)(args.ws + WS_OA))
+#define OB ((bf16*)(args.ws + WS_XN) + DM)
+#define HB ((bf16*)(args.ws + WS_H))
+#define LA ((float*)(args.ws + WS_LA))
+#define LBp ((float*)(args.ws + WS_LA) + 3 * (size_t)M * 8)
+struct Args { const float* in[17]; float* dout; unsigned char* ws; };
 __global__ void __launch_bounds__(NWAVES * 64, 2) fwd_megakernel(Args args) {
     extern __shared__ __attribute__((aligned(16))) unsigned char lds_raw[];
     cg::grid_group grid = cg::this_grid();
@@ -534,18 +603,6 @@
     const int tid = threadIdx.x, lane = tid & 63, wave = __builtin_amdgcn_readfirstlane(tid >> 6);
     const int G = gridDim.x, bx = blockIdx.x;
     if (tid < 2) ((LAS unsigned*)(lds + MISC_OFF))[tid] = 0u;
-    unsigned char* ws = args.ws;
-    const float* xp = args.in[0]; const float* xs = args.in[1]; const float* norm1 = args.in[2]; const float* w_in = args.in[3];
-    const float* qna = args.in[4]; const float* kna = args.in[5]; const float* qnb = args.in[6]; const float* knb = args.in[7]; const float* sinkb = args.in[8];
-    const float* ona = args.in[9]; const float* onb = args.in[10]; const float* w_out = args.in[11]; const float* norm2 = args.in[12]; const float* w_up = args.in[13];
-    const float* conv_w = args.in[14]; const float* conv_b = args.in[15]; const float* w_down = args.in[16];
-    float* out = args.out;
-    float* SSQ = (float*)(ws + WS_SSQ);
-    bf16* WIN = (bf16*)(ws + WS_WIN); bf16* WOUT = (bf16*)(ws + WS_WOUT); bf16* WUP = (bf16*)(ws + WS_WUP); bf16* WDN = (bf16*)(ws + WS_WDN);
-    bf16* XN = (bf16*)(ws + WS_XN) + DM;
-    bf16* PROJ = (bf16*)(ws + WS_PROJ); bf16* Y = (bf16*)(ws + WS_PROJ);
-    bf16* OA = (bf16*)(ws + WS_OA); bf16* OB = (bf16*)(ws + WS_XN) + DM; bf16* HB = (bf16*)(ws + WS_H);
-    float* LA = (float*)(ws + WS_LA); float* LBp = LA + 3 * (size_t)M * 8;
     const int gw = bx * NWAVES + wave, NGW = G * NWAVES;
 
     {
@@ -559,11 +616,11 @@
             p0_transpose_item<0>(w_down, DFF, DM, WDN, nullptr, scr, r, lane);
         }
         for (int m = gw * 4; m < M; m += NGW * 4) rms_rows4_to_bf16(m < MP ? xp + (size_t)m * DM : xs + (size_t)(m - MP) * DM, norm1, XN + (size_t)m * DM, lane);
-        if (bx == 0) for (int i = tid; i < XCD_BAR_WORDS; i += 512) ((unsigned*)(ws + WS_BAR))[i] = 0u;
+        if (bx == 0) for (int i = tid; i < XCD_BAR_WORDS; i += 512) ((unsigned*)(args.ws + WS_BAR))[i] = 0u;
         for (int i = bx * 512 + tid; i < M; i += G * 512) SSQ[i] = 0.f;
     }
     grid.sync();
-    XcdBarrier bar = xcd_barrier_post((unsigned*)(ws + WS_BAR), (volatile LAS unsigned*)(lds + MISC_OFF));
+    XcdBarrier bar = xcd_barrier_post((unsigned*)(args.ws + WS_BAR), (volatile LAS unsigned*)(lds + MISC_OFF));
 
     {
         pg8::Gemm g{XN, WIN, M, INW, DM, 256}; pg8::StaticOrder S; S.init(M, INW, G, bx);
@@ -574,46 +631,63 @@
 
     {
         const float gqa = fabsf(qna[lane]), gka = fabsf(kna[lane]);
-        const float negMa = -8.0f * wave_max(gqa) * wave_max(gka) * LOG2E;
-        const int half = wave >> 2, w4 = wave & 3, th = tid & 255;
-        LAS unsigned char* Kl = lds + half * 65536; LAS unsigned char* Vl = Kl + 32768;
-        for (int u = bx; u < 4608; u += G) {
-            const int su = 2 * u + half, c = su / 3072, rem = su % 3072, h = rem / 384, gch = rem % 384;
-            const int dshift = 2 * c;
-            int seq0, S, lc; if (gch < 128) { seq0 = 0; S = 16384; lc = gch; } else { seq0 = MP + 2048 * ((gch - 128) >> 4); S = 2048; lc = (gch - 128) & 15; }
-            const int Ls = S >> dshift, nch = Ls >> 7, res = lc / nch, cc = lc % nch;
-            const int tok0 = seq0 + res;
-            __syncthreads();
-            stage_kv<256, 256>(Kl, Vl, PROJ, KA_OFF + h * 64, VA_OFF + h * 64, tok0, dshift, 128 * cc - 64, Ls, kna, th);
-            const int iq0 = 128 * cc + 32 * w4;
-            bf16x8 qf[4];
-            load_q(qf, PROJ + (size_t)(tok0 + ((iq0 + (lane & 31)) << dshift)) * INW + QA_OFF + h * 64, qna, lane);
-            __syncthreads();
-            f32x16 o[2]; float l = 0.f;
-#pragma unroll
-            for (int r = 0; r < 16; ++r) { o[0][r] = 0.f; o[1][r] = 0.f; }
-            const float slope2 = exp2f(-0.5f * (float)(h + 9)) * (float)(1 << dshift) * LOG2E;
-            attn_task<5, 64>(Kl, Vl, 256 * 64, 32 * w4, iq0 - 64, Ls, qf, slope2, negMa, o, l, lane);
-            store_partial(o, l, OA + (size_t)c * M * 512, LA + (size_t)c * M * 8, tok0 + (iq0 << dshift), dshift, h, lane);
+        const float boundA = __builtin_bit_cast(float, __builtin_amdgcn_readfirstlane(__builtin_bit_cast(int, 8.0f * wave_max(gqa) * wave_max(gka) * LOG2E)));
+        const float negMa = boundA > 40.f ? -boundA : 0.f;
+        {
+            const int half = wave >> 2, w4 = wave & 3, th = tid & 255;
+            LAS unsigned char* Kl = lds + half * 65536; LAS unsigned char* Vl = Kl + 32768;
+            const f32x4 gk0 = *(const f32x4*)(kna + 8 * (th & 7)), gk1 = *(const f32x4*)(kna + 8 * (th & 7) + 4);
+            const int ubase = (G == 256) ? (bx & 7) * 576 + (bx >> 3) : bx, ustep = (G == 256) ? 32 : G, uend = (G == 256) ? (bx & 7) * 576 + 576 : 4608;
+            v4u kr[8], vr[8], qraw[4]; AUnit nx = decode_a(2 * ubase + half);
+            if (ubase < uend) { stage_load<256, 256>(kr, vr, PROJ, KA_OFF + nx.h * 64, VA_OFF + nx.h * 64, nx.tok0, nx.dshift, 128 * nx.cc - 64, nx.Ls, th);
+                load_q_raw(qraw, PROJ + (size_t)(nx.tok0 + ((128 * nx.cc + 32 * w4 + (lane & 31)) << nx.dshift)) * INW + QA_OFF + nx.h * 64, lane); }
+            for (int u = ubase; u < uend; u += ustep) {
+                const AUnit a = nx;
+                LDS_BAR();
+                stage_write<256, 256>(kr, vr, Kl, Vl, 128 * a.cc - 64, a.Ls, gk0, gk1, th);
+                bf16x8 qf[4]; norm_q(qf, qraw, qna, lane);
+                LDS_BAR();
+                if (u + ustep < uend) { nx = decode_a(2 * (u + ustep) + half);
+                    stage_load<256, 256>(kr, vr, PROJ, KA_OFF + nx.h * 64, VA_OFF + nx.h * 64, nx.tok0, nx.dshift, 128 * nx.cc - 64, nx.Ls, th);
+                    load_q_raw(qraw, PROJ + (size_t)(nx.tok0 + ((128 * nx.cc + 32 * w4 + (lane & 31)) << nx.dshift)) * INW + QA_OFF + nx.h * 64, lane); }
+                const int iq0 = 128 * a.cc + 32 * w4;
+                f32x16 o[2]; float l = 0.f;
+#pragma unroll
+                for (int r = 0; r < 16; ++r) { o[0][r] = 0.f; o[1][r] = 0.f; }
+                const float slope2 = exp2f(-0.5f * (float)(a.h + 9)) * (float)(1 << a.dshift) * LOG2E;
+                if (iq0 - 64 < 0 || iq0 + 96 > a.Ls) attn_task<5, 64, true>(Kl, Vl, 256 * 64, 32 * w4, iq0 - 64, a.Ls, qf, slope2, negMa, o, l, lane);
+                else attn_task<5, 64, false>(Kl, Vl, 256 * 64, 32 * w4, iq0 - 64, a.Ls, qf, slope2, negMa, o, l, lane);
+                store_partial(o, l, OA + (size_t)a.c * M * 512, LA + (size_t)a.c * M * 8, a.tok0 + (iq0 << a.dshift), a.dshift, a.h, lane);
+            }
         }
         const float gqb = fabsf(qnb[lane]), gkb = fabsf(knb[lane]);
-        const float negMb = -8.0f * wave_max(gqb) * wave_max(gkb) * LOG2E;
-        LAS unsigned char* Kb = lds; LAS unsigned char* Vb = lds + 40960;
-        for (int u = bx; u < 1536; u += G) {
-            const int g2 = u / 768, cb = u % 768;
-            int seq0, S, lcb; if (cb < 256) { seq0 = 0; S = 16384; lcb = cb; } else { seq0 = MP + 2048 * ((cb - 256) >> 5); S = 2048; lcb = (cb - 256) & 31; }
-            __syncthreads();
-            stage_kv<320, 512>(Kb, Vb, PROJ, KB_OFF + g2 * 64, VB_OFF + g2 * 64, seq0, 0, 64 * lcb - 128, S, knb, tid);
-            const int hb = 4 * g2 + (wave >> 1), iq0 = 64 * lcb + 32 * (wave & 1);
-            bf16x8 qf[4];
-            load_q(qf, PROJ + (size_t)(seq0 + iq0 + (lane & 31)) * INW + QB_OFF + hb * 64, qnb, lane);
-            __syncthreads();
-            f32x16 o[2]; float l = 0.f;
-#pragma unroll
-            for (int r = 0; r < 16; ++r) { o[0][r] = 0.f; o[1][r] = 0.f; }
-            const float slope2 = exp2f(-0.5f * (float)(hb + 1)) * LOG2E;
-            attn_task<9, 128>(Kb, Vb, 320 * 64, 32 * (wave & 1), iq0 - 128, S, qf, slope2, negMb, o, l, lane);
-            store_partial(o, l, OB, LBp, seq0 + iq0, 0, hb, lane);
+        const float boundB = __builtin_bit_cast(float, __builtin_amdgcn_readfirstlane(__builtin_bit_cast(int, 8.0f * wave_max(gqb) * wave_max(gkb) * LOG2E)));
+        const float negMb = boundB > 40.f ? -boundB : 0.f;
+        {
+            LAS unsigned char* Kb = lds; LAS unsigned char* Vb = lds + 40960;
+            const f32x4 gk0 = *(const f32x4*)(knb + 8 * (tid & 7)), gk1 = *(const f32x4*)(knb + 8 * (tid & 7) + 4);
+            const int ubase = (G == 256) ? (bx & 7) * 192 + (bx >> 3) : bx, ustep = (G == 256) ? 32 : G, uend = (G == 256) ? (bx & 7) * 192 + 192 : 1536;
+            v4u kr[5], vr[5], qraw[4]; BUnit nx = decode_b(ubase);
+            if (ubase < uend) { stage_load<320, 512>(kr, vr, PROJ, KB_OFF + nx.g2 * 64, VB_OFF + nx.g2 * 64, nx.seq0, 0, 64 * nx.lcb - 128, nx.S, tid);
+                load_q_raw(qraw, PROJ + (size_t)(nx.seq0 + 64 * nx.lcb + 32 * (wave & 1) + (lane & 31)) * INW + QB_OFF + (4 * nx.g2 + (wave >> 1)) * 64, lane); }
+            for (int u = ubase; u < uend; u += ustep) {
+                const BUnit b = nx;
+                LDS_BAR();
+                stage_write<320, 512>(kr, vr, Kb, Vb, 64 * b.lcb - 128, b.S, gk0, gk1, tid);
+                bf16x8 qf[4]; norm_q(qf, qraw, qnb, lane);
+                LDS_BAR();
+                if (u + ustep < uend) { nx = decode_b(u + ustep);
+                    stage_load<320, 512>(kr, vr, PROJ, KB_OFF + nx.g2 * 64, VB_OFF + nx.g2 * 64, nx.seq0, 0, 64 * nx.lcb - 128, nx.S, tid);
+                    load_q_raw(qraw, PROJ + (size_t)(nx.seq0 + 64 * nx.lcb + 32 * (wave & 1) + (lane & 31)) * INW + QB_OFF + (4 * nx.g2 + (wave >> 1)) * 64, lane); }
+                const int hb = 4 * b.g2 + (wave >> 1), iq0 = 64 * b.lcb + 32 * (wave & 1);
+                f32x16 o[2]; float l = 0.f;
+#pragma unroll
+                for (int r = 0; r < 16; ++r) { o[0][r] = 0.f; o[1][r] = 0.f; }
+                const float slope2 = exp2f(-0.5f * (float)(hb + 1)) * LOG2E;
+                if (iq0 - 128 < 0 || iq0 + 160 > b.S) attn_task<9, 128, true>(Kb, Vb, 320 * 64, 32 * (wave & 1), iq0 - 128, b.S, qf, slope2, negMb, o, l, lane);
+                else attn_task<9, 128, false>(Kb, Vb, 320 * 64, 32 * (wave & 1), iq0 - 128, b.S, qf, slope2, negMb, o, l, lane);
+                store_partial(o, l, OB, LBp, b.seq0 + iq0, 0, hb, lane);
+            }
         }
         xcd_barrier(bar);
         {
@@ -657,7 +731,7 @@
 
     {
         pg8::Gemm g{Y, WOUT, M, DM, DM, 256}; pg8::StaticOrder S; S.init(M, DM, G, bx);
-        pg8::EpiOut E{xp, xs, out, XN, SSQ};
+        pg8::EpiOut E{xp, xs, XN, SSQ};
         pg8::gemm_phase<pg8::EpiOut, pg8::StaticOrder, PG8_ALIGN, PG8_SP2>(lds, g, S, E);
     }
     xcd_barrier(bar);
@@ -671,11 +745,14 @@
 
     {
         pg8::Gemm g{HB, WDN, M, DM, DFF, 256}; pg8::StaticOrder S; S.init(M, DM, G, bx);
-        pg8::EpiDown E{out};
+        pg8::EpiDown E{XN, out};
         pg8::gemm_phase<pg8::EpiDown, pg8::StaticOrder, PG8_ALIGN, PG8_SP2>(lds, g, S, E);
     }
 }
 
+#undef out
+#undef xp
+#undef xs
 extern "C" void kernel_launch(void* const* d_in, const int* in_sizes, int n_in, void* d_out, int out_size, void* d_ws, size_t ws_size, hipStream_t stream) {
     static int grid = 0;
     if (grid == 0) {
@@ -691,7 +768,7 @@
     if (grid < 0) return;
     Args a{};
     for (int i = 0; i < 17; ++i) a.in[i] = (const float*)d_in[i];
-    a.out = (float*)d_out; a.ws = (unsigned char*)d_ws;
+    a.dout = (float*)d_out; a.ws = (unsigned char*)d_ws;
     void* kargs[] = {&a};
     hipError_t e = hipLaunchCooperativeKernel((const void*)fwd_megakernel, dim3(grid), dim3(NWAVES * 64), kargs, LDS_BYTES, stream);
     if (e != hipSuccess) fprintf(stderr, "kernel_launch: cooperative launch failed: %s\n", hipGetErrorString(e));
```
